# Kernel tuning notes

Hardware: AMD Instinct MI355X
Metric: run time of the kernel (lower is better)

The kernel has to match this reference:

```python
"""Hybrid streaming-encoder trunk: DEPTH layers of parallel head groups (Hymba-style).

Each layer: h = RMSNorm(x); one combined input projection h @ w_in whose columns are
partitioned into three head groups that all read the same normalised input:
  A) Mamba-2 SSD group (8 heads x 64, 2 B/C groups, state 128, causal depthwise conv on x/B/C,
     chunked SSD scan, SiLU(z) gate + grouped gated RMSNorm),
  B) RWKV-7 time-mixing group (4 heads x 64, token shift, low-rank data-dependent decay and
     in-context learning rate, generalised delta-rule vector-valued state, GroupNorm, bonus, SiLU gate),
  C) memory cross-attention group (4 heads x 64 into 256 memory tokens, SiLU gate).
Group outputs are concatenated (512 + 256 + 256 = D_MODEL) -> one output projection -> RMSNorm
(sandwich post-norm) -> residual add. Memory keys/values are projected once and shared by all layers.

Inputs:  x (BATCH, SEQ, D_MODEL), mem (BATCH, 256, D_MODEL), plus parameters.
Output:  (BATCH, SEQ, D_MODEL).
"""
import jax, jax.numpy as jnp
from jax import lax

D_MODEL = 1024
BATCH = 1
SEQ = 16384
DEPTH = 4

CHUNK = 64
MEM_LEN = 256
D_MIX = D_MODEL
HEAD_DIM = 64
SSM_WIDTH = D_MIX // 2
SSM_HEADS = SSM_WIDTH // HEAD_DIM
SSM_GROUPS = 2
SSM_STATE = 128
CONV_WIDTH = 4
CONV_DIM = SSM_WIDTH + 2 * SSM_GROUPS * SSM_STATE
SSM_IN = CONV_DIM + SSM_WIDTH + SSM_HEADS
RWKV_WIDTH = D_MIX // 4
RWKV_HEADS = RWKV_WIDTH // HEAD_DIM
DECAY_LORA = 64
AAA_LORA = 64
RWKV_IN = 4 * RWKV_WIDTH + DECAY_LORA + AAA_LORA
XATTN_WIDTH = D_MIX - SSM_WIDTH - RWKV_WIDTH
XATTN_HEADS = XATTN_WIDTH // HEAD_DIM
XATTN_IN = 2 * XATTN_WIDTH
IN_WIDTH = SSM_IN + RWKV_IN + XATTN_IN
NORM_EPS = 1e-6
LNX_EPS = 64e-5
L2_EPS = 1e-12


def rmsnorm(x, w):
    xf = x.astype(jnp.float32)
    y = xf * lax.rsqrt(jnp.mean(xf * xf, axis=-1, keepdims=True) + NORM_EPS)
    return (y * w.astype(jnp.float32)).astype(x.dtype)


def causal_dwconv(u, w, b):
    L = u.shape[1]
    up = jnp.pad(u, ((0, 0), (CONV_WIDTH - 1, 0), (0, 0)))
    out = b
    for j in range(CONV_WIDTH):
        out = out + up[:, j:j + L, :] * w[j]
    return out


def ssd_chunked(xs, dt, A, Bg, Cg):
    """Mamba-2 SSD. xs (b,l,h,p), dt (b,l,h), A (h,), Bg/Cg (b,l,g,n); float32."""
    b, l, h, p = xs.shape
    g, n = Bg.shape[2], Bg.shape[3]
    nc = l // CHUNK
    rep = h // g
    Bh = jnp.repeat(Bg, rep, axis=2).reshape(b, nc, CHUNK, h, n)
    Ch = jnp.repeat(Cg, rep, axis=2).reshape(b, nc, CHUNK, h, n)
    xdt = (xs * dt[..., None]).reshape(b, nc, CHUNK, h, p)
    a_cs = jnp.cumsum((dt * A).reshape(b, nc, CHUNK, h), axis=2)
    seg = a_cs[:, :, :, None, :] - a_cs[:, :, None, :, :]
    causal = jnp.tril(jnp.ones((CHUNK, CHUNK), dtype=bool))[None, None, :, :, None]
    decay_qs = jnp.exp(jnp.where(causal, seg, -jnp.inf))
    scores = jnp.einsum('bcqhn,bcshn->bcqsh', Ch, Bh) * decay_qs
    y_diag = jnp.einsum('bcqsh,bcshp->bcqhp', scores, xdt)
    decay_to_end = jnp.exp(a_cs[:, :, -1:, :] - a_cs)
    states = jnp.einsum('bcqhn,bcqhp->bchpn', Bh * decay_to_end[..., None], xdt)
    chunk_decay = jnp.exp(a_cs[:, :, -1, :])

    def step(carry, inp):
        st, dec = inp
        return carry * dec[:, :, None, None] + st, carry

    init = jnp.zeros((b, h, p, n), jnp.float32)
    _, prev = lax.scan(step, init, (jnp.moveaxis(states, 1, 0), jnp.moveaxis(chunk_decay, 1, 0)))
    prev = jnp.moveaxis(prev, 0, 1)
    y_off = jnp.einsum('bcqhn,bchpn->bcqhp', Ch * jnp.exp(a_cs)[..., None], prev)
    return (y_diag + y_off).reshape(b, l, h, p)


def mamba2_group(u, conv_w, conv_b, dt_bias, a_log, d_skip, norm_w):
    b, l, _ = u.shape
    xbc = jax.nn.silu(causal_dwconv(u[..., :CONV_DIM], conv_w, conv_b)).astype(jnp.float32)
    z = u[..., CONV_DIM:CONV_DIM + SSM_WIDTH].astype(jnp.float32)
    dt_raw = u[..., CONV_DIM + SSM_WIDTH:].astype(jnp.float32)
    xs = xbc[..., :SSM_WIDTH].reshape(b, l, SSM_HEADS, HEAD_DIM)
    Bg = xbc[..., SSM_WIDTH:SSM_WIDTH + SSM_GROUPS * SSM_STATE].reshape(b, l, SSM_GROUPS, SSM_STATE)
    Cg = xbc[..., SSM_WIDTH + SSM_GROUPS * SSM_STATE:].reshape(b, l, SSM_GROUPS, SSM_STATE)
    dt = jax.nn.softplus(dt_raw + dt_bias.astype(jnp.float32))
    A = -jnp.exp(a_log.astype(jnp.float32))
    y = ssd_chunked(xs, dt, A, Bg, Cg) + d_skip.astype(jnp.float32)[:, None] * xs
    y = y.reshape(b, l, SSM_WIDTH) * jax.nn.silu(z)
    yg = y.reshape(b, l, SSM_GROUPS, SSM_WIDTH // SSM_GROUPS)
    yg = yg * lax.rsqrt(jnp.mean(yg * yg, axis=-1, keepdims=True) + NORM_EPS)
    y = yg.reshape(b, l, SSM_WIDTH) * norm_w.astype(jnp.float32)
    return y.astype(u.dtype)


def rwkv7_recurrence(r, w, k, v, a_vec, b_vec):
    """S_t = S_{t-1} (diag(w_t) + a_t^T b_t) + v_t^T k_t ; y_t = S_t r_t. Inputs (b,l,h,d) float32."""
    b, l, h, d = r.shape

    def step(S, inp):
        r_t, w_t, k_t, v_t, a_t, b_t = inp
        sa = jnp.einsum('bhij,bhj->bhi', S, a_t)
        S = S * w_t[:, :, None, :] + sa[..., None] * b_t[:, :, None, :] + v_t[..., None] * k_t[:, :, None, :]
        return S, jnp.einsum('bhij,bhj->bhi', S, r_t)

    S0 = jnp.zeros((b, h, d, d), jnp.float32)
    xs = (jnp.moveaxis(r, 1, 0), jnp.moveaxis(w, 1, 0), jnp.moveaxis(k, 1, 0),
          jnp.moveaxis(v, 1, 0), jnp.moveaxis(a_vec, 1, 0), jnp.moveaxis(b_vec, 1, 0))
    _, ys = lax.scan(step, S0, xs)
    return jnp.moveaxis(ys, 0, 1)


def rwkv7_group(u, mu, w0, w2, a0, a2, k_k, k_a, r_k, lnx_w, lnx_b):
    b, l, _ = u.shape
    prev = jnp.pad(u, ((0, 0), (1, 0), (0, 0)))[:, :l, :]
    us = (u + (prev - u) * mu).astype(jnp.float32)
    W = RWKV_WIDTH
    r, k, v, g = us[..., :W], us[..., W:2 * W], us[..., 2 * W:3 * W], us[..., 3 * W:4 * W]
    w_lat = us[..., 4 * W:4 * W + DECAY_LORA]
    a_lat = us[..., 4 * W + DECAY_LORA:]
    w_log = -jax.nn.softplus(-(w0.astype(jnp.float32) + jnp.tanh(w_lat) @ w2.astype(jnp.float32))) - 0.5
    decay = jnp.exp(-jnp.exp(w_log))
    a = jax.nn.sigmoid(a0.astype(jnp.float32) + a_lat @ a2.astype(jnp.float32))
    kk = (k * k_k.astype(jnp.float32)).reshape(b, l, RWKV_HEADS, HEAD_DIM)
    kk = kk / jnp.maximum(jnp.sqrt(jnp.sum(kk * kk, axis=-1, keepdims=True)), L2_EPS)
    k = k * (1.0 + (a - 1.0) * k_a.astype(jnp.float32))
    hs = lambda t: t.reshape(b, l, RWKV_HEADS, HEAD_DIM)
    rh, kh, vh, ah = hs(r), hs(k), hs(v), hs(a)
    y = rwkv7_recurrence(rh, hs(decay), kh, vh, -kk, kk * ah)
    mean = jnp.mean(y, axis=-1, keepdims=True)
    var = jnp.mean(jnp.square(y - mean), axis=-1, keepdims=True)
    y = (y - mean) * lax.rsqrt(var + LNX_EPS)
    y = y * lnx_w.astype(jnp.float32).reshape(RWKV_HEADS, HEAD_DIM) \
        + lnx_b.astype(jnp.float32).reshape(RWKV_HEADS, HEAD_DIM)
    bonus = jnp.sum(rh * kh * r_k.astype(jnp.float32), axis=-1, keepdims=True) * vh
    y = (y + bonus).reshape(b, l, W) * jax.nn.silu(g)
    return y.astype(u.dtype)


def memory_xattn_group(u, mem_k, mem_v):
    b, l, _ = u.shape
    q = u[..., :XATTN_WIDTH].reshape(b, l, XATTN_HEADS, HEAD_DIM)
    g = u[..., XATTN_WIDTH:]
    s = jnp.einsum('blhd,bmhd->bhlm', q.astype(jnp.float32), mem_k.astype(jnp.float32)) * (HEAD_DIM ** -0.5)
    p = jax.nn.softmax(s, axis=-1)
    o = jnp.einsum('bhlm,bmhd->blhd', p, mem_v.astype(jnp.float32)).reshape(b, l, XATTN_WIDTH)
    return (o * jax.nn.silu(g.astype(jnp.float32))).astype(u.dtype)


def setup_inputs(seed: int = 0) -> dict:
    key = jax.random.key(seed)
    ks = jax.random.split(key, 24)
    f32 = jnp.float32
    nrm = lambda k, shape, scale: jax.random.normal(k, shape, f32) * scale
    dt = jnp.exp(jax.random.uniform(ks[8], (DEPTH, SSM_HEADS), f32)
                 * (jnp.log(0.1) - jnp.log(0.001)) + jnp.log(0.001))
    return {
        "x": nrm(ks[0], (BATCH, SEQ, D_MODEL), 1.0),
        "mem": nrm(ks[1], (BATCH, MEM_LEN, D_MODEL), 1.0),
        "mem_norm_w": 1.0 + nrm(ks[2], (D_MODEL,), 0.02),
        "w_mem_kv": nrm(ks[3], (D_MODEL, 2 * XATTN_WIDTH), D_MODEL ** -0.5),
        "pre_norm_w": 1.0 + nrm(ks[4], (DEPTH, D_MODEL), 0.02),
        "w_in": nrm(ks[5], (DEPTH, D_MODEL, IN_WIDTH), D_MODEL ** -0.5),
        "conv_w": nrm(ks[6], (DEPTH, CONV_WIDTH, CONV_DIM), 0.5),
        "conv_b": nrm(ks[7], (DEPTH, CONV_DIM), 0.02),
        "dt_bias": dt + jnp.log(-jnp.expm1(-dt)),
        "a_log": jnp.log(jax.random.uniform(ks[9], (DEPTH, SSM_HEADS), f32, 1.0, 16.0)),
        "d_skip": 1.0 + nrm(ks[10], (DEPTH, SSM_HEADS), 0.1),
        "ssm_norm_w": 1.0 + nrm(ks[11], (DEPTH, SSM_WIDTH), 0.02),
        "shift_mu": jax.random.uniform(ks[12], (DEPTH, RWKV_IN), f32),
        "w0": jax.random.uniform(ks[13], (DEPTH, RWKV_WIDTH), f32, -4.0, 1.0),
        "w2": nrm(ks[14], (DEPTH, DECAY_LORA, RWKV_WIDTH), 0.1),
        "a0": nrm(ks[15], (DEPTH, RWKV_WIDTH), 0.1),
        "a2": nrm(ks[16], (DEPTH, AAA_LORA, RWKV_WIDTH), 0.3 * AAA_LORA ** -0.5),
        "k_k": 0.85 + nrm(ks[17], (DEPTH, RWKV_WIDTH), 0.02),
        "k_a": 1.0 + nrm(ks[18], (DEPTH, RWKV_WIDTH), 0.02),
        "r_k": nrm(ks[19], (DEPTH, RWKV_HEADS, HEAD_DIM), 0.1),
        "lnx_w": 1.0 + nrm(ks[20], (DEPTH, RWKV_WIDTH), 0.02),
        "lnx_b": nrm(ks[21], (DEPTH, RWKV_WIDTH), 0.02),
        "w_out": nrm(ks[22], (DEPTH, D_MIX, D_MODEL), D_MIX ** -0.5),
        "post_norm_w": 1.0 + nrm(ks[23], (DEPTH, D_MODEL), 0.02),
    }


def reference(x, mem, mem_norm_w, w_mem_kv, pre_norm_w, w_in, conv_w, conv_b, dt_bias, a_log,
              d_skip, ssm_norm_w, shift_mu, w0, w2, a0, a2, k_k, k_a, r_k, lnx_w, lnx_b,
              w_out, post_norm_w):
    b = mem.shape[0]
    kv = rmsnorm(mem, mem_norm_w) @ w_mem_kv
    mem_k = kv[..., :XATTN_WIDTH].reshape(b, MEM_LEN, XATTN_HEADS, HEAD_DIM)
    mem_v = kv[..., XATTN_WIDTH:].reshape(b, MEM_LEN, XATTN_HEADS, HEAD_DIM)
    for i in range(DEPTH):
        h = rmsnorm(x, pre_norm_w[i])
        u = h @ w_in[i]
        y_ssm = mamba2_group(u[..., :SSM_IN], conv_w[i], conv_b[i], dt_bias[i], a_log[i],
                             d_skip[i], ssm_norm_w[i])
        y_rwkv = rwkv7_group(u[..., SSM_IN:SSM_IN + RWKV_IN], shift_mu[i], w0[i], w2[i], a0[i],
                             a2[i], k_k[i], k_a[i], r_k[i], lnx_w[i], lnx_b[i])
        y_mem = memory_xattn_group(u[..., SSM_IN + RWKV_IN:], mem_k, mem_v)
        y = jnp.concatenate([y_ssm, y_rwkv, y_mem], axis=-1)
        x = x + rmsnorm(y @ w_out[i], post_norm_w[i])
    return x
```

## Files before the change

kernel.hip:

```cpp
#include <hip/hip_runtime.h>
#include <cstdio>
#include <cstdint>

__device__ __forceinline__ int otid() { int t = threadIdx.x; asm volatile("" : "+v"(t)); return t; }
namespace pg8 {
#define PG8_LAS __attribute__((address_space(3)))
typedef unsigned short bf16_t;
typedef short bf16x8 __attribute__((ext_vector_type(8)));
typedef float f32x4 __attribute__((ext_vector_type(4)));
typedef unsigned u32x4 __attribute__((ext_vector_type(4)));
constexpr int BM = 256, BK = 64, HALF = 128, HTB = HALF * BK * 2  , STAGE_BYTES = 8 * HTB, NXCD = 8, WGM = 8;

__host__ __device__ __forceinline__ int lds_byte(int r, int c) { const int st = (r >> 4) * 2 + (c >> 5), rr = r & 15, cc = c & 31, ob = rr * 64 + cc * 2; return st * 1024 + (ob ^ (((ob >> 9) & 1) << 5)); }
__host__ __device__ __forceinline__ void stage_rc(int b, int& R, int& C) { const int st = b / 1024, sb = b % 1024, swz = sb ^ (((sb >> 9) & 1) << 5); R = (st >> 1) * 16 + swz / 64; C = (st & 1) * 32 + (swz % 64) / 2; }
__host__ __device__ __forceinline__ int perm32(int rho) { const int n = rho >> 4, i = rho & 15; return 8 * (i >> 2) + 4 * n + (i & 3); }

struct Unit { int pm, pn; };
struct Gemm { const bf16_t* A; const bf16_t* Bt; int M, N, K; };

struct StaticOrder {
    int nM, nN, nwg, G, c;
    __host__ __device__ void init(int M, int N, int G_, int c_) { nM = M / BM; nN = N / BM; nwg = nM * nN; G = G_; c = c_; }
    __host__ __device__ bool next(int i, Unit& u) const {
        const long L = (long)i * G + c; if (L >= nwg) return false;
        int wgid = (int)L; { const int q = nwg / NXCD, r = nwg % NXCD, xcd = wgid % NXCD, off = wgid / NXCD; wgid = (xcd < r ? xcd * (q + 1) : r * (q + 1) + (xcd - r) * q) + off; }
        const int nig = WGM * nN, gid = wgid / nig, fm = gid * WGM, gsz = (nM - fm) < WGM ? (nM - fm) : WGM;
        u.pm = fm + ((wgid % nig) % gsz); u.pn = (wgid % nig) / gsz; return true;
    }
    __device__ __forceinline__ void a_ready(const Unit&) const {}
    __device__ __forceinline__ void done(const Unit&) const {}
};


__device__ __forceinline__ unsigned cvt_pk_bf16(float lo, float hi) { unsigned r; asm volatile("v_cvt_pk_bf16_f32 %0, %1, %2" : "=v"(r) : "v"(lo), "v"(hi)); return r; }
struct EpiBf16 {
    static constexpr bool PERM = true, AFTER_DRAIN = false;
    bf16_t* O; int ldc;
    __device__ __forceinline__ void operator()(const f32x4 (&acc)[2][2][4][2], const Unit& u, int wr, int wc, int fr, int fq) const {
        const int row0 = u.pm * BM + wr * 64 + fr; const int col0 = u.pn * BM + wc * 32 + 8 * fq;
#pragma unroll
        for (int ai = 0; ai < 2; ++ai)
#pragma unroll
            for (int m = 0; m < 4; ++m) { bf16_t* rowp = O + (size_t)(row0 + ai * HALF + m * 16) * ldc + col0;
#pragma unroll
                for (int bj = 0; bj < 2; ++bj) { const f32x4 v0 = acc[ai][bj][m][0], v1 = acc[ai][bj][m][1];
                    u32x4 w; w.x = cvt_pk_bf16(v0[0], v0[1]); w.y = cvt_pk_bf16(v0[2], v0[3]); w.z = cvt_pk_bf16(v1[0], v1[1]); w.w = cvt_pk_bf16(v1[2], v1[3]);
                    *(u32x4*)(rowp + bj * HALF) = w; } }
    }
};
struct EpiF32 {
    static constexpr bool PERM = false, AFTER_DRAIN = false;
    float* C; int ldc;
    __device__ __forceinline__ void operator()(const f32x4 (&acc)[2][2][4][2], const Unit& u, int wr, int wc, int fr, int fq) const {
        const int row0 = u.pm * BM + wr * 64 + fr, col0 = u.pn * BM + wc * 32 + 4 * fq;
#pragma unroll
        for (int ai = 0; ai < 2; ++ai)
#pragma unroll
            for (int m = 0; m < 4; ++m) { float* rowp = C + (size_t)(row0 + ai * HALF + m * 16) * ldc + col0;
#pragma unroll
                for (int bj = 0; bj < 2; ++bj)
#pragma unroll
                    for (int n = 0; n < 2; ++n) *(f32x4*)(rowp + bj * HALF + n * 16) = acc[ai][bj][m][n]; }
    }
};

template <class Epi, class Sched, bool ALIGN_EPI = false, bool SP2 = false>
__device__ __forceinline__ void gemm_phase(PG8_LAS unsigned char* lds, const Gemm g, const Sched& S, const Epi& E) {
    const int tid = otid(), wid = __builtin_amdgcn_readfirstlane(tid >> 6), lane = tid & 63, wr = wid >> 2, wc = wid & 3, fr = lane & 15, fq = lane >> 4;
    const int K = g.K, nt = K / BK;
    unsigned voffA[2], voffB[2];
#pragma unroll
    for (int i = 0; i < 2; ++i) { int R, C; stage_rc(tid * 16 + i * 8192, R, C); const int Rb = Epi::PERM ? ((R & ~31) + perm32(R & 31)) : R;
        voffA[i] = (unsigned)(R * K + C) * 2u; voffB[i] = (unsigned)(Rb * K + C) * 2u; }
    const size_t kstep = (size_t)(BK * 2);
    const size_t hstep = (size_t)HALF * K * 2;
    const size_t tstep = 2 * hstep;
    const unsigned ldsw = (unsigned)wid * 1024u;
    const int aoff = lds_byte(wr * 64 + fr, fq * 8), boff = lds_byte(wc * 32 + fr, fq * 8);
#define PG8_SA(b, h) (((b) * 2 + (h)) * HTB)
#define PG8_SB(b, h) ((4 + (b) * 2 + (h)) * HTB)
#define PG8_STAGE(bufoff, gbase, voff) do { _Pragma("unroll") for (int _i = 0; _i < 2; ++_i) \
        __builtin_amdgcn_global_load_lds((const unsigned*)((const char*)(gbase) + (voff)[_i]), (PG8_LAS unsigned*)(lds + (bufoff) + ldsw + _i * 8192), 16, 0, 0); } while (0)
#define PG8_LDA(dst, b, h) do { _Pragma("unroll") for (int m = 0; m < 4; ++m) _Pragma("unroll") for (int k = 0; k < 2; ++k) dst[m][k] = *(const PG8_LAS bf16x8*)(lds + PG8_SA(b, h) + aoff + m * 2048 + k * 1024); } while (0)
#define PG8_LDB(dst, b, h) do { _Pragma("unroll") for (int n = 0; n < 2; ++n) _Pragma("unroll") for (int k = 0; k < 2; ++k) dst[n][k] = *(const PG8_LAS bf16x8*)(lds + PG8_SB(b, h) + boff + n * 2048 + k * 1024); } while (0)
#define PG8_MMA(ai, bj, At, Bt) do { __builtin_amdgcn_s_setprio(1); _Pragma("unroll") for (int m = 0; m < 4; ++m) _Pragma("unroll") for (int n = 0; n < 2; ++n) _Pragma("unroll") for (int k = 0; k < 2; ++k) \
        acc[ai][bj][m][n] = __builtin_amdgcn_mfma_f32_16x16x32_bf16(Bt[n][k], At[m][k], acc[ai][bj][m][n], 0, 0, 0); __builtin_amdgcn_s_setprio(0); } while (0)
#define PG8_WAIT_V(n) asm volatile("s_waitcnt vmcnt(" #n ")" ::: "memory")
#define PG8_WAIT_L(n) asm volatile("s_waitcnt lgkmcnt(" #n ")" ::: "memory")
#define PG8_BAR __builtin_amdgcn_s_barrier()
#define PG8_SCHED __builtin_amdgcn_sched_barrier(0)
    Unit cur, nxt; int ui = 0;
    if (!S.next(0, cur)) return;
    f32x4 acc[2][2][4][2];
#pragma unroll
    for (int a = 0; a < 2; ++a)
#pragma unroll
        for (int b = 0; b < 2; ++b)
#pragma unroll
            for (int m = 0; m < 4; ++m)
#pragma unroll
                for (int n = 0; n < 2; ++n) acc[a][b][m][n] = (f32x4){0.f, 0.f, 0.f, 0.f};
    bf16x8 At[4][2], B0[2][2], B1[2][2];
    const char* cA = (const char*)g.A + (size_t)cur.pm * tstep; const char* cB = (const char*)g.Bt + (size_t)cur.pn * tstep;
    S.a_ready(cur);
    if constexpr (SP2) {
        PG8_STAGE(PG8_SB(0, 0), cB, voffB); PG8_STAGE(PG8_SB(0, 1), cB + hstep, voffB); PG8_STAGE(PG8_SA(0, 0), cA, voffA); PG8_STAGE(PG8_SA(0, 1), cA + hstep, voffA);
        if (wr == 1) PG8_BAR;
        PG8_WAIT_V(2); PG8_BAR;
        PG8_STAGE(PG8_SB(1, 0), cB + kstep, voffB); PG8_STAGE(PG8_SA(1, 0), cA + kstep, voffA); PG8_STAGE(PG8_SB(1, 1), cB + hstep + kstep, voffB);
        PG8_WAIT_V(6); PG8_BAR;
    } else {
        PG8_STAGE(PG8_SB(0, 0), cB, voffB); PG8_STAGE(PG8_SA(0, 0), cA, voffA); PG8_STAGE(PG8_SB(0, 1), cB + hstep, voffB); PG8_STAGE(PG8_SA(0, 1), cA + hstep, voffA);
        if (wr == 1) PG8_BAR;
        PG8_WAIT_V(4); PG8_BAR;
        PG8_STAGE(PG8_SB(1, 0), cB + kstep, voffB); PG8_STAGE(PG8_SA(1, 0), cA + kstep, voffA); PG8_STAGE(PG8_SB(1, 1), cB + hstep + kstep, voffB);
        PG8_WAIT_V(6); PG8_BAR;
    }
    for (;;) {
        const bool has_next = S.next(ui + 1, nxt);
        const char* nA = has_next ? (const char*)g.A + (size_t)nxt.pm * tstep : cA; const char* nB = has_next ? (const char*)g.Bt + (size_t)nxt.pn * tstep : cB;
        for (int t = 0; t < nt; t += 2) {
            const bool last = (t == nt - 2);
            const char* a1 = cA + (size_t)(t + 1) * kstep;
            const char* a2 = last ? nA : cA + (size_t)(t + 2) * kstep; const char* b2 = last ? nB : cB + (size_t)(t + 2) * kstep;
            const char* a3 = a2 + kstep; const char* b3 = b2 + kstep;
            if (last && has_next) S.a_ready(nxt);
            if constexpr (SP2) {
            PG8_LDB(B0, 0, 0); PG8_LDB(B1, 0, 1); PG8_SCHED; PG8_LDA(At, 0, 0); PG8_STAGE(PG8_SA(1, 1), a1 + hstep, voffA);
            PG8_WAIT_V(8); PG8_WAIT_L(0); PG8_BAR; PG8_MMA(0, 0, At, B0); PG8_MMA(0, 1, At, B1); PG8_BAR; PG8_SCHED;
            PG8_LDA(At, 0, 1); PG8_STAGE(PG8_SB(0, 0), b2, voffB); PG8_STAGE(PG8_SB(0, 1), b2 + hstep, voffB); PG8_STAGE(PG8_SA(0, 0), a2, voffA);
            PG8_WAIT_V(8); PG8_WAIT_L(0); PG8_BAR; PG8_MMA(1, 0, At, B0); PG8_MMA(1, 1, At, B1); PG8_BAR; PG8_SCHED;
            PG8_LDB(B0, 1, 0); PG8_LDB(B1, 1, 1); PG8_SCHED; PG8_LDA(At, 1, 0); PG8_STAGE(PG8_SA(0, 1), a2 + hstep, voffA);
            PG8_WAIT_V(8); PG8_WAIT_L(0); PG8_BAR; PG8_MMA(0, 0, At, B0); PG8_MMA(0, 1, At, B1); PG8_BAR; PG8_SCHED;
            PG8_LDA(At, 1, 1); PG8_STAGE(PG8_SB(1, 0), b3, voffB); PG8_STAGE(PG8_SB(1, 1), b3 + hstep, voffB); PG8_STAGE(PG8_SA(1, 0), a3, voffA);
            PG8_WAIT_V(8); PG8_WAIT_L(0); PG8_BAR; PG8_MMA(1, 0, At, B0); PG8_MMA(1, 1, At, B1); PG8_BAR; PG8_SCHED;
            } else {
            PG8_LDB(B0, 0, 0); PG8_SCHED; PG8_LDA(At, 0, 0); PG8_STAGE(PG8_SA(1, 1), a1 + hstep, voffA);
            PG8_WAIT_L(8); PG8_BAR; PG8_WAIT_L(0); PG8_MMA(0, 0, At, B0); PG8_BAR; PG8_SCHED;
            PG8_LDB(B1, 0, 1); PG8_STAGE(PG8_SB(0, 0), b2, voffB);
            PG8_BAR; PG8_WAIT_L(0); PG8_MMA(0, 1, At, B1); PG8_BAR;
            PG8_LDA(At, 0, 1); PG8_STAGE(PG8_SA(0, 0), a2, voffA);
            PG8_BAR; PG8_WAIT_L(0); PG8_MMA(1, 0, At, B0); PG8_BAR; PG8_SCHED;
            PG8_STAGE(PG8_SB(0, 1), b2 + hstep, voffB);
            PG8_WAIT_V(6); PG8_BAR; PG8_MMA(1, 1, At, B1); PG8_BAR;
            PG8_LDB(B0, 1, 0); PG8_SCHED; PG8_LDA(At, 1, 0); PG8_STAGE(PG8_SA(0, 1), a2 + hstep, voffA);
            PG8_WAIT_L(8); PG8_BAR; PG8_WAIT_L(0); PG8_MMA(0, 0, At, B0); PG8_BAR; PG8_SCHED;
            PG8_LDB(B1, 1, 1); PG8_STAGE(PG8_SB(1, 0), b3, voffB);
            PG8_BAR; PG8_WAIT_L(0); PG8_MMA(0, 1, At, B1); PG8_BAR;
            PG8_LDA(At, 1, 1); PG8_STAGE(PG8_SA(1, 0), a3, voffA);
            PG8_BAR; PG8_WAIT_L(0); PG8_MMA(1, 0, At, B0); PG8_BAR; PG8_SCHED;
            PG8_STAGE(PG8_SB(1, 1), b3 + hstep, voffB);
            PG8_WAIT_V(6); PG8_BAR; PG8_MMA(1, 1, At, B1); PG8_BAR;
            }
        }
        if constexpr (ALIGN_EPI) { if (wr == 0) PG8_BAR; }
        if constexpr (!Epi::AFTER_DRAIN) { E(acc, cur, wr, wc, fr, fq); S.done(cur); }
        if (!has_next) break;
#pragma unroll
        for (int a = 0; a < 2; ++a)
#pragma unroll
            for (int b = 0; b < 2; ++b)
#pragma unroll
                for (int m = 0; m < 4; ++m)
#pragma unroll
                    for (int n = 0; n < 2; ++n) acc[a][b][m][n] = (f32x4){0.f, 0.f, 0.f, 0.f};
        cur = nxt; cA = nA; cB = nB; ++ui;
        if constexpr (ALIGN_EPI) { if (wr == 1) PG8_BAR; }
    }
    PG8_WAIT_V(0);
    if constexpr (!ALIGN_EPI) { if (wr == 0) PG8_BAR; }
    PG8_BAR;
    if constexpr (Epi::AFTER_DRAIN) { E.fused(acc, cur, wr, wc, fr, fq, lds, wid, lane); S.done(cur); }
#undef PG8_SA
#undef PG8_SB
#undef PG8_STAGE
#undef PG8_LDA
#undef PG8_LDB
#undef PG8_MMA
#undef PG8_WAIT_V
#undef PG8_WAIT_L
#undef PG8_BAR
#undef PG8_SCHED
}
}

constexpr int M = 16384, D = 1024, DEPTH = 4, NU = 3328, NWIN = 3208, NCHUNK = 256;
constexpr int MEM_LEN = 256;
constexpr int C_XS = 0, C_B = 512, C_C = 768, C_Z = 1024, C_R = 1536, C_K = 1792, C_V = 2048, C_G = 2304, C_WL = 2560, C_AL = 2624, C_DT = 2688, C_Q = 2816, C_GX = 3072;
constexpr float NORM_EPS = 1e-6f, LNX_EPS = 64e-5f;

#define LAS __attribute__((address_space(3)))
#define GAS __attribute__((address_space(1)))
typedef unsigned short bf16;
typedef short bf16x8 __attribute__((ext_vector_type(8)));
typedef float f32x4 __attribute__((ext_vector_type(4)));

typedef __bf16 bf16v2_t __attribute__((ext_vector_type(2)));
__device__ __forceinline__ unsigned cvt2bf(float lo, float hi) { bf16v2_t v; v[0] = (__bf16)lo; v[1] = (__bf16)hi; return __builtin_bit_cast(unsigned, v); }
__device__ __forceinline__ unsigned f2bf(float f) { return cvt2bf(f, 0.f) & 0xffffu; }
__device__ __forceinline__ float bf2f(unsigned b) { return __uint_as_float(b << 16); }
__device__ __forceinline__ float us2f(short s) { return bf2f((unsigned)(unsigned short)s); }
typedef unsigned u32x2 __attribute__((ext_vector_type(2)));
typedef unsigned u32x4v __attribute__((ext_vector_type(4)));
__device__ __forceinline__ u32x2 pack4(float a, float b, float c, float d) { u32x2 o; o.x = cvt2bf(a, b); o.y = cvt2bf(c, d); return o; }
__device__ __forceinline__ bf16x8 pack8(const float (&v)[8]) { const u32x4v t = (u32x4v){cvt2bf(v[0], v[1]), cvt2bf(v[2], v[3]), cvt2bf(v[4], v[5]), cvt2bf(v[6], v[7])}; return __builtin_bit_cast(bf16x8, t); }
__device__ __forceinline__ float wave_sum(float v) {
#pragma unroll
    for (int o = 1; o < 64; o <<= 1) v += __shfl_xor(v, o);
    return v;
}
__device__ __forceinline__ float silu_f(float x) { return x * __builtin_amdgcn_rcpf(1.f + __expf(-x)); }
__device__ __forceinline__ float softplus_f(float x) { return fmaxf(x, 0.f) + __logf(1.f + __expf(-fabsf(x))); }
__device__ __forceinline__ float sigmoid_f(float x) { return __builtin_amdgcn_rcpf(1.f + __expf(-x)); }

__device__ __forceinline__ bf16x8 ld_frag(const LAS bf16* base, int ld, int row0, int k0, int lane) {
    return *(const LAS bf16x8*)(base + (row0 + (lane & 15)) * ld + k0 + (lane >> 4) * 8);
}
#define MFMA16(a, b, c) __builtin_amdgcn_mfma_f32_16x16x32_bf16((a), (b), (c), 0, 0, 0)

#define XB_TMO      128
#define XB_XCNT(j)  (256  + 64 * (j))
#define XB_XSUB(j)  (1280 + 64 * (j))
#define XB_XGEN(j)  (2304 + 64 * (j))
#define XB_TOP      3328
#define XB_TOPGEN   3392
#define XCD_BAR_WORDS 3456
#define XB_SPIN_CAP (1u << 22)

__device__ __forceinline__ unsigned xb_ld(unsigned* p)              { return __hip_atomic_load(p, __ATOMIC_RELAXED, __HIP_MEMORY_SCOPE_AGENT); }
__device__ __forceinline__ unsigned xb_add(unsigned* p, unsigned v) { return __hip_atomic_fetch_add(p, v, __ATOMIC_RELAXED, __HIP_MEMORY_SCOPE_AGENT); }
__device__ __forceinline__ unsigned xb_xcc_id() { return (unsigned)__builtin_amdgcn_s_getreg((3 << 11) | 20) & 0xFu; }
#define XB_SPIN(cond, bar) do { unsigned _sp = 0; while (cond) { __builtin_amdgcn_s_sleep(1); \
    if ((++_sp & 255u) == 0u) { if (xb_ld(&(bar)[XB_TMO])) break; if (_sp > XB_SPIN_CAP) { atomicAdd(&(bar)[XB_TMO], 1u); break; } } } } while (0)

struct XcdBarrier {
    unsigned* bar; unsigned x;
    volatile LAS unsigned* st;
};

__device__ __forceinline__ XcdBarrier xcd_barrier_post(unsigned* bar, volatile LAS unsigned* st) {
    XcdBarrier b; b.bar = bar; b.x = xb_xcc_id(); b.st = st;
    if (otid() == 0) (void)xb_add(&bar[XB_XCNT(b.x)], 1u);
    return b;
}
__device__ __forceinline__ void xcd_barrier_complete(unsigned* bar, unsigned x, unsigned& nloc, unsigned& nx) {
    const unsigned G = gridDim.x * gridDim.y * gridDim.z;
    unsigned sum, cnt, mine, sp = 0u;
    for (;;) {
        sum = 0u; cnt = 0u; mine = 0u;
#pragma unroll
        for (unsigned j = 0; j < 16; ++j) { const unsigned c = xb_ld(&bar[XB_XCNT(j)]); sum += c; cnt += (c > 0u) ? 1u : 0u; }
        mine = xb_ld(&bar[XB_XCNT(x)]);
        if (sum == G) break;
        __builtin_amdgcn_s_sleep(1);
        if ((++sp & 255u) == 0u) { if (xb_ld(&bar[XB_TMO])) break; if (sp > XB_SPIN_CAP) { atomicAdd(&bar[XB_TMO], 1u); break; } }
    }
    nloc = mine > 0u ? mine : 1u; nx = cnt > 0u ? cnt : 1u;
}

__device__ __forceinline__ void xcd_barrier(const XcdBarrier& b) {
    asm volatile("s_waitcnt vmcnt(0)" ::: "memory");
    __syncthreads();
    if (otid() == 0) {
        unsigned* bar = b.bar;
        __builtin_amdgcn_s_waitcnt(0);
        unsigned nloc = b.st[0], nx = b.st[1];
        if (nloc == 0u) { xcd_barrier_complete(bar, b.x, nloc, nx); b.st[0] = nloc; b.st[1] = nx; }
        const unsigned old = xb_add(&bar[XB_XSUB(b.x)], 1u);
        const unsigned gen = old / nloc;
        if (old + 1u == (gen + 1u) * nloc) {
            __builtin_amdgcn_fence(__ATOMIC_RELEASE, "agent");
            asm volatile("s_waitcnt vmcnt(0)" ::: "memory");
            const unsigned og = xb_add(&bar[XB_TOP], 1u);
            const unsigned tg = og / nx;
            if (og + 1u == (tg + 1u) * nx) xb_add(&bar[XB_TOPGEN], 1u);
            else XB_SPIN(xb_ld(&bar[XB_TOPGEN]) == tg, bar);
            __builtin_amdgcn_fence(__ATOMIC_ACQUIRE, "agent");
            xb_add(&bar[XB_XGEN(b.x)], 1u);
            asm volatile("s_waitcnt vmcnt(0)" ::: "memory");
        } else {
            XB_SPIN(xb_ld(&bar[XB_XGEN(b.x)]) == gen, bar);
            __builtin_amdgcn_fence(__ATOMIC_ACQUIRE, "agent");
            asm volatile("s_waitcnt vmcnt(0)" ::: "memory");
        }
    }
    __syncthreads();
}


struct Params {
    const float *x, *mem, *mem_norm_w, *w_mem_kv, *pre_norm_w, *w_in, *conv_w, *conv_b, *dt_bias, *a_log, *d_skip, *ssm_norm_w,
                *shift_mu, *w0, *w2, *a0, *a2, *k_k, *k_a, *r_k, *lnx_w, *lnx_b, *w_out, *post_norm_w;
    float* out;
    unsigned char* ws;
};
constexpr size_t MiB = 1u << 20;
constexpr size_t WS_CTL = 0, WS_WIN = 1 * MiB, WS_WOUT = 27 * MiB, WS_KV = 35 * MiB, WS_H = 36 * MiB, WS_U = 68 * MiB, WS_R = 172 * MiB, WS_END = 256 * MiB;
constexpr size_t WS_W2T = WS_KV + 256 * 1024;
constexpr size_t WS_ST = WS_R, WS_CD = WS_R + 32 * MiB, WS_BS = WS_CD + 65536;
constexpr size_t WS_Q1 = WS_R + 34 * MiB, WS_Y0 = WS_R + 42 * MiB, WS_PCT = WS_R + 50 * MiB, WS_GC = WS_R + 58 * MiB, WS_S0 = WS_R + 66 * MiB, WS_PGT = WS_R + 74 * MiB, WS_GG = WS_R + 75 * MiB;
static_assert(WS_GG + 64 * 8192 <= WS_END && WS_BS + (size_t)16384 * 16 <= WS_Q1, "ws map");


constexpr size_t WS_PB = 128 * 1024;
constexpr int PB_PRENW = 1024, PB_CONVW = 5120, PB_CONVB = 21504, PB_DTB = 25600, PB_ALOG = 25632, PB_DSKIP = 25664, PB_SSMNW = 25728, PB_MU = 27776, PB_W0 = 32384, PB_W2 = 33408,
              PB_A0 = 98944, PB_A2 = 99968, PB_KK = 165504, PB_KA = 166528, PB_RK = 167552, PB_LNW = 168576, PB_LNB = 169600, PB_POSTNW = 170624, PB_END = 174720;
static_assert(WS_PB + (size_t)PB_END * 4 <= 1 * MiB, "blob inside the control MiB");
#define PBP(P, off) ((const float*)((P).ws + WS_PB) + (off))
__device__ __forceinline__ int win_src_col(int n) {
    if (n < 1536) return n;
    if (n < 2560) return n + 8;
    if (n < 2816) { const int j = n - 2560; if (j < 64) return 2568 + j; if (j < 128) return 2632 + (j - 64); if (j < 136) return 1536 + (j - 128); return -1; }
    return n - 120;
}
template <bool WIN>
__device__ __forceinline__ void transpose_tile(const float* src, int src_ld, bf16* dst, int K, int n0, int k0, LAS float* scr) {
    const int tx = otid() & 63, ty = otid() >> 6;
    const int sc = WIN ? win_src_col(n0 + tx) : (n0 + tx);
#pragma unroll
    for (int kk = ty; kk < 64; kk += 8) scr[kk * 65 + tx] = sc >= 0 ? src[(size_t)(k0 + kk) * src_ld + sc] : 0.f;
    __syncthreads();
#pragma unroll
    for (int nn = ty; nn < 64; nn += 8) dst[(size_t)(n0 + nn) * K + k0 + tx] = (bf16)f2bf(scr[tx * 65 + nn]);
    __syncthreads();
}
__device__ __forceinline__ void stage_prep_weights(const Params& P, LAS unsigned char* lds, int item) {
    LAS float* scr = (LAS float*)lds;
    constexpr int T_IN = (NU / 64) * (D / 64);
    constexpr int T_OUT = (D / 64) * (D / 64);
    if (item < DEPTH * T_IN) { const int l = item / T_IN, r = item % T_IN, nb = r / 16, kb = r % 16;
        transpose_tile<true>(P.w_in + (size_t)l * D * NWIN, NWIN, (bf16*)(P.ws + WS_WIN) + (size_t)l * NU * D, D, nb * 64, kb * 64, scr); }
    else { const int it = item - DEPTH * T_IN; const int l = it / T_OUT, r = it % T_OUT, nb = r / 16, kb = r % 16;
        transpose_tile<false>(P.w_out + (size_t)l * D * D, D, (bf16*)(P.ws + WS_WOUT) + (size_t)l * D * D, D, nb * 64, kb * 64, scr); }
}
constexpr int N_PREP_ITEMS = DEPTH * ((NU / 64) * (D / 64) + (D / 64) * (D / 64));


__device__ __forceinline__ void stage_blob(const Params& P, int gtid, int gthreads) {
    float* pb = (float*)(P.ws + WS_PB);
#define CPY(src, off, n) for (int i = gtid; i < (n); i += gthreads) pb[(off) + i] = (src)[i];
    CPY(P.mem_norm_w, 0, 1024) CPY(P.pre_norm_w, PB_PRENW, 4096) CPY(P.conv_w, PB_CONVW, 16384) CPY(P.conv_b, PB_CONVB, 4096) CPY(P.dt_bias, PB_DTB, 32) CPY(P.a_log, PB_ALOG, 32) CPY(P.d_skip, PB_DSKIP, 32)
    CPY(P.ssm_norm_w, PB_SSMNW, 2048) CPY(P.shift_mu, PB_MU, 4608) CPY(P.w0, PB_W0, 1024) CPY(P.w2, PB_W2, 65536) CPY(P.a0, PB_A0, 1024) CPY(P.a2, PB_A2, 65536) CPY(P.k_k, PB_KK, 1024) CPY(P.k_a, PB_KA, 1024)
    CPY(P.r_k, PB_RK, 1024) CPY(P.lnx_w, PB_LNW, 1024) CPY(P.lnx_b, PB_LNB, 1024) CPY(P.post_norm_w, PB_POSTNW, 4096)
#undef CPY
    bf16* wi = (bf16*)(P.ws + WS_W2T);
    for (int i = gtid; i < 65536; i += gthreads) { const int j = i & 63, ch = (i >> 6) & 63, h = (i >> 12) & 3, l = i >> 14;
        wi[i] = (bf16)f2bf(P.w2[((size_t)l * 64 + j) * 256 + h * 64 + ch]); wi[65536 + i] = (bf16)f2bf(P.a2[((size_t)l * 64 + j) * 256 + h * 64 + ch]); }
}
__device__ __forceinline__ void stage_memkv(const Params& P, LAS unsigned char* lds, int m) {
    LAS float* xs = (LAS float*)lds; LAS float* red = xs + 1024;
    const int tid = otid();
    const float v0 = P.mem[(size_t)m * D + tid], v1 = P.mem[(size_t)m * D + 512 + tid];
    float s = wave_sum(v0 * v0 + v1 * v1);
    if ((tid & 63) == 0) red[tid >> 6] = s;
    __syncthreads();
    float tot = 0.f;
#pragma unroll
    for (int w = 0; w < 8; ++w) tot += red[w];
    const float rstd = rsqrtf(tot * (1.f / D) + NORM_EPS);
    xs[tid] = v0 * rstd * P.mem_norm_w[tid]; xs[512 + tid] = v1 * rstd * P.mem_norm_w[512 + tid];
    __syncthreads();
    float acc = 0.f;
#pragma unroll 8
    for (int k = 0; k < D; ++k) acc += xs[k] * P.w_mem_kv[(size_t)k * 512 + tid];
    {   const int hh = (tid >> 6) & 3, d = tid & 63;
        if (tid < 256) ((bf16*)(P.ws + WS_KV))[(size_t)(hh * 256 + m) * 64 + d] = (bf16)f2bf(acc);
        else ((bf16*)(P.ws + WS_KV) + 65536)[(size_t)(hh * 64 + d) * 256 + m] = (bf16)f2bf(acc); }
    __syncthreads();
}

__device__ __forceinline__ void prenorm_row(const float* xrow, const float* w, bf16* orow, int lane) {
    const f32x4* xr = (const f32x4*)xrow + lane; const f32x4* wr = (const f32x4*)w + lane;
    f32x4 v[4]; float s = 0.f;
#pragma unroll
    for (int j = 0; j < 4; ++j) { v[j] = xr[64 * j]; s += (v[j].x * v[j].x + v[j].y * v[j].y) + (v[j].z * v[j].z + v[j].w * v[j].w); }
    const float rstd = rsqrtf(wave_sum(s) * (1.f / D) + NORM_EPS);
    unsigned long long* o8 = (unsigned long long*)orow + lane;
#pragma unroll
    for (int j = 0; j < 4; ++j) { const f32x4 ww = wr[64 * j];
        const unsigned lo = f2bf(v[j].x * rstd * ww.x) | (f2bf(v[j].y * rstd * ww.y) << 16), hi = f2bf(v[j].z * rstd * ww.z) | (f2bf(v[j].w * rstd * ww.w) << 16);
        o8[64 * j] = (unsigned long long)lo | ((unsigned long long)hi << 32); }
}
__device__ __forceinline__ void post_row(const float* orow, const float* xin, const float* pw, float* xout, const float* nw, bf16* hrow, int lane) {
    const f32x4* orr = (const f32x4*)orow + lane; const f32x4* xr = (const f32x4*)xin + lane; const f32x4* pr = (const f32x4*)pw + lane;
    f32x4 v[4]; float s = 0.f;
#pragma unroll
    for (int j = 0; j < 4; ++j) { v[j] = orr[64 * j]; s += (v[j].x * v[j].x + v[j].y * v[j].y) + (v[j].z * v[j].z + v[j].w * v[j].w); }
    const float rstd = rsqrtf(wave_sum(s) * (1.f / D) + NORM_EPS);
    float s2 = 0.f;
#pragma unroll
    for (int j = 0; j < 4; ++j) { const f32x4 xx = xr[64 * j], pp = pr[64 * j]; v[j] = xx + v[j] * rstd * pp; s2 += (v[j].x * v[j].x + v[j].y * v[j].y) + (v[j].z * v[j].z + v[j].w * v[j].w);
        ((f32x4*)xout + lane)[64 * j] = v[j]; }
    if (hrow) {
        const float rstd2 = rsqrtf(wave_sum(s2) * (1.f / D) + NORM_EPS);
        const f32x4* wr = (const f32x4*)nw + lane; unsigned long long* o8 = (unsigned long long*)hrow + lane;
#pragma unroll
        for (int j = 0; j < 4; ++j) { const f32x4 ww = wr[64 * j];
            const unsigned lo = f2bf(v[j].x * rstd2 * ww.x) | (f2bf(v[j].y * rstd2 * ww.y) << 16), hi = f2bf(v[j].z * rstd2 * ww.z) | (f2bf(v[j].w * rstd2 * ww.w) << 16);
            o8[64 * j] = (unsigned long long)lo | ((unsigned long long)hi << 32); }
    }
}

constexpr int XA_KLD = 72, XA_VLD = 264;
constexpr int XA_LDS = (256 * XA_KLD + 64 * XA_VLD) * 2;
__device__ __forceinline__ void stage_xattn(const Params& P, LAS unsigned char* lds, int item) {
    const int tid = otid(), lane = tid & 63, wave = tid >> 6, quad = lane >> 4, l15 = lane & 15;
    const int tile = item >> 2, h = item & 3, t0 = tile * 256;
    LAS bf16* Ks = (LAS bf16*)lds; LAS bf16* VT = Ks + 256 * XA_KLD;
    const bf16* KB = (const bf16*)(P.ws + WS_KV) + (size_t)h * 256 * 64; const bf16* VB = (const bf16*)(P.ws + WS_KV) + 65536 + (size_t)h * 64 * 256;
    const bf16* U = (const bf16*)(P.ws + WS_U); bf16* Y = (bf16*)(P.ws + WS_H);
    u32x4v kp[4], vp[4];
#pragma unroll
    for (int i = 0; i < 4; ++i) { const int e = tid + i * 512; kp[i] = *(const u32x4v*)(KB + e * 8); vp[i] = *(const u32x4v*)(VB + e * 8); }
    bf16x8 qf[2][2]; u32x2 gx[2][4];
#pragma unroll
    for (int rb = 0; rb < 2; ++rb) { const bf16* up = U + (size_t)(t0 + wave * 32 + rb * 16 + l15) * NU + h * 64;
#pragma unroll
        for (int s_ = 0; s_ < 2; ++s_) qf[rb][s_] = *(const bf16x8*)(up + C_Q + s_ * 32 + quad * 8);
#pragma unroll
        for (int db = 0; db < 4; ++db) gx[rb][db] = *(const u32x2*)(up + C_GX + db * 16 + quad * 4); }
#pragma unroll
    for (int i = 0; i < 4; ++i) { const int e = tid + i * 512;
        *(LAS u32x4v*)(Ks + (e >> 3) * XA_KLD + (e & 7) * 8) = kp[i]; *(LAS u32x4v*)(VT + (e >> 5) * XA_VLD + (e & 31) * 8) = vp[i]; }
    __syncthreads();
#pragma unroll
    for (int rb = 0; rb < 2; ++rb) {
        f32x4 acc[16];
#pragma unroll
        for (int mb = 0; mb < 16; ++mb) { acc[mb] = (f32x4){0.f, 0.f, 0.f, 0.f};
#pragma unroll
            for (int s_ = 0; s_ < 2; ++s_) acc[mb] = MFMA16(ld_frag(Ks, XA_KLD, mb * 16, s_ * 32, lane), qf[rb][s_], acc[mb]); }
        float m_ = -3.0e38f;
#pragma unroll
        for (int mb = 0; mb < 16; ++mb)
#pragma unroll
            for (int r = 0; r < 4; ++r) { acc[mb][r] *= 0.125f; m_ = fmaxf(m_, acc[mb][r]); }
        m_ = fmaxf(m_, __shfl_xor(m_, 16)); m_ = fmaxf(m_, __shfl_xor(m_, 32));
        float sm = 0.f; u32x2 pk[16];
#pragma unroll
        for (int mb = 0; mb < 16; ++mb) { float p[4];
#pragma unroll
            for (int r = 0; r < 4; ++r) { p[r] = __expf(acc[mb][r] - m_); sm += p[r]; }
            pk[mb] = pack4(p[0], p[1], p[2], p[3]); }
        sm += __shfl_xor(sm, 16); sm += __shfl_xor(sm, 32);
        f32x4 o4[4];
#pragma unroll
        for (int db = 0; db < 4; ++db) o4[db] = (f32x4){0.f, 0.f, 0.f, 0.f};
#pragma unroll
        for (int ks = 0; ks < 8; ++ks) {
            bf16x8 pb; { const u32x4v t4 = (u32x4v){pk[2 * ks].x, pk[2 * ks].y, pk[2 * ks + 1].x, pk[2 * ks + 1].y}; pb = __builtin_bit_cast(bf16x8, t4); }
#pragma unroll
            for (int db = 0; db < 4; ++db) { const LAS bf16* vpn = VT + (db * 16 + l15) * XA_VLD + ks * 32 + quad * 4;
                const u32x2 v0 = *(const LAS u32x2*)vpn, v1 = *(const LAS u32x2*)(vpn + 16);
                const u32x4v t4 = (u32x4v){v0.x, v0.y, v1.x, v1.y};
                o4[db] = MFMA16(__builtin_bit_cast(bf16x8, t4), pb, o4[db]); } }
        const float inv = 1.f / sm; const int t = t0 + wave * 32 + rb * 16 + l15;
#pragma unroll
        for (int db = 0; db < 4; ++db) { const u32x2 g = gx[rb][db];
            *(u32x2*)(Y + (size_t)t * D + 768 + h * 64 + db * 16 + quad * 4) = pack4(o4[db][0] * inv * silu_f(bf2f(g.x & 0xffffu)), o4[db][1] * inv * silu_f(bf2f(g.x >> 16)),
                                                                                   o4[db][2] * inv * silu_f(bf2f(g.y & 0xffffu)), o4[db][3] * inv * silu_f(bf2f(g.y >> 16))); }
        __builtin_amdgcn_sched_barrier(0);
    }
    __syncthreads();
}

__device__ __forceinline__ void conv8x8(const bf16* U, int ts, int col, const float* cw, const float* cb, float (&o)[8][8]) {
    bf16x8 rows[11];
#pragma unroll
    for (int i = 0; i < 11; ++i) { const int tt = ts - 3 + i; rows[i] = (bf16x8){0, 0, 0, 0, 0, 0, 0, 0}; if (tt >= 0) rows[i] = *(const bf16x8*)(U + (size_t)tt * NU + col); }
    float w[4][8], b[8];
#pragma unroll
    for (int k = 0; k < 8; ++k) { b[k] = cb[col + k];
#pragma unroll
        for (int j = 0; j < 4; ++j) w[j][k] = cw[j * 1024 + col + k]; }
#pragma unroll
    for (int tok = 0; tok < 8; ++tok)
#pragma unroll
        for (int k = 0; k < 8; ++k) {
            const float a = b[k] + w[0][k] * us2f(rows[tok][k]) + w[1][k] * us2f(rows[tok + 1][k]) + w[2][k] * us2f(rows[tok + 2][k]) + w[3][k] * us2f(rows[tok + 3][k]);
            o[tok][k] = silu_f(a); }
}
__device__ __forceinline__ void ssd_dt(const Params& P, int l, int g, float raw, LAS float* dtS, LAS float* acS, int tid) {
    if (tid < 256) { const int hh = tid >> 6, q = tid & 63, h = g * 4 + hh;
        const float dt = softplus_f(raw + PBP(P, PB_DTB)[l * 8 + h]);
        const float A = -__expf(PBP(P, PB_ALOG)[l * 8 + h]);
        float v = dt * A;
#pragma unroll
        for (int o = 1; o < 64; o <<= 1) { const float t = __shfl_up(v, o); if (q >= o) v += t; }
        dtS[hh * 64 + q] = dt; acS[hh * 64 + q] = v; }
}
constexpr int S1_LDS = 2048 + (4 * 64 * 72 + 128 * 72) * 2;
__device__ __forceinline__ void stage_ssd_s1(const Params& P, int l, LAS unsigned char* lds, int item) {
    const int tid = otid(), lane = tid & 63, wave = tid >> 6, quad = lane >> 4, l15 = lane & 15;
    const int c = item >> 1, g = item & 1, t0 = c * 64;
    LAS float* dtS = (LAS float*)lds; LAS float* acS = dtS + 256; LAS bf16* XT = (LAS bf16*)(lds + 2048); LAS bf16* BT = XT + 4 * 64 * 72;
    const bf16* U = (const bf16*)(P.ws + WS_U);
    const float raw = tid < 256 ? bf2f(U[(size_t)(t0 + (tid & 63)) * NU + C_DT + g * 4 + (tid >> 6)]) : 0.f;
    const int tseg = tid & 7, cg = tid >> 3; const bool isx = cg < 32;
    const int j0 = isx ? cg * 8 : (cg - 32) * 8, col = isx ? C_XS + g * 256 + j0 : C_B + g * 128 + j0;
    float o[8][8];
    if (tid < 384) conv8x8(U, t0 + tseg * 8, col, PBP(P, PB_CONVW) + (size_t)l * 4 * 1024, PBP(P, PB_CONVB) + l * 1024, o);
    ssd_dt(P, l, g, raw, dtS, acS, tid);
    __syncthreads();
    if (tid < 384) {
        const int hh = j0 >> 6, p0 = j0 & 63;
        float sc[8];
#pragma unroll
        for (int tok = 0; tok < 8; ++tok) { const int q = tseg * 8 + tok; sc[tok] = isx ? dtS[hh * 64 + q] * __expf(acS[hh * 64 + 63] - acS[hh * 64 + q]) : 1.f; }
        LAS bf16* dst = isx ? XT + (hh * 64 + p0) * 72 + tseg * 8 : BT + j0 * 72 + tseg * 8;
#pragma unroll
        for (int k = 0; k < 8; ++k) { float v[8];
#pragma unroll
            for (int tok = 0; tok < 8; ++tok) v[tok] = o[tok][k] * sc[tok];
            *(LAS bf16x8*)(dst + k * 72) = pack8(v); }
    }
    __syncthreads();
    { const int hh = wave >> 1, nh = wave & 1, h = g * 4 + hh;
        bf16* ST = (bf16*)(P.ws + WS_ST) + ((size_t)(c * 8 + h) * 64) * 128;
#pragma unroll
        for (int pb = 0; pb < 4; ++pb)
#pragma unroll
            for (int nb = 0; nb < 4; ++nb) { f32x4 acc = (f32x4){0.f, 0.f, 0.f, 0.f};
#pragma unroll
                for (int ks = 0; ks < 2; ++ks) acc = MFMA16(ld_frag(BT, 72, nh * 64 + nb * 16, ks * 32, lane), ld_frag(XT + hh * 64 * 72, 72, pb * 16, ks * 32, lane), acc);
                *(u32x2*)(ST + (size_t)(pb * 16 + l15) * 128 + nh * 64 + nb * 16 + quad * 4) = pack4(acc[0], acc[1], acc[2], acc[3]); }
        if (tid < 4) ((float*)(P.ws + WS_CD))[c * 8 + g * 4 + tid] = __expf(acS[tid * 64 + 63]);
    }
    __syncthreads();
}
__device__ __forceinline__ void stage_ssd_scan(const Params& P, LAS unsigned char* lds, int blk) {
    const int tid = otid(), pi = tid & 63, seg = tid >> 6;
    LAS float* cdS = (LAS float*)lds; LAS float* segL = cdS + 256; LAS float* segD = segL + 8 * 128;
    bf16* ST = (bf16*)(P.ws + WS_ST); const float* CD = (const float*)(P.ws + WS_CD);
    const int e0 = blk * 128 + pi * 2, h = (blk * 128) >> 13;
    if (tid < 256) cdS[tid] = CD[tid * 8 + h];
    unsigned v[32];
#pragma unroll
    for (int k = 0; k < 32; ++k) v[k] = *(const unsigned*)(ST + (size_t)(seg * 32 + k) * 65536 + e0);
    __syncthreads();
    float L0 = 0.f, L1 = 0.f, Dt = 1.f;
#pragma unroll
    for (int k = 0; k < 32; ++k) { const float d = cdS[seg * 32 + k]; L0 = L0 * d + bf2f(v[k] & 0xffffu); L1 = L1 * d + bf2f(v[k] >> 16); Dt *= d; }
    segL[seg * 128 + pi * 2] = L0; segL[seg * 128 + pi * 2 + 1] = L1; if (pi == 0) segD[seg] = Dt;
    __syncthreads();
    float c0 = 0.f, c1 = 0.f;
    for (int s2 = 0; s2 < seg; ++s2) { const float d = segD[s2]; c0 = c0 * d + segL[s2 * 128 + pi * 2]; c1 = c1 * d + segL[s2 * 128 + pi * 2 + 1]; }
#pragma unroll
    for (int k = 0; k < 32; ++k) { const float d = cdS[seg * 32 + k]; const unsigned o = f2bf(c0) | (f2bf(c1) << 16);
        c0 = c0 * d + bf2f(v[k] & 0xffffu); c1 = c1 * d + bf2f(v[k] >> 16);
        *(unsigned*)(ST + (size_t)(seg * 32 + k) * 65536 + e0) = o; }
    __syncthreads();
}
constexpr int S3_LDS = 3072 + (2 * 64 * 136 + 4 * 64 * 72 + 8 * 32 * 72) * 2;
__device__ __forceinline__ void stage_ssd_s3(const Params& P, int l, LAS unsigned char* lds, int item) {
    const int tid = otid(), lane = tid & 63, wave = tid >> 6, quad = lane >> 4, l15 = lane & 15;
    const int c = item >> 1, g = item & 1, t0 = c * 64;
    LAS float* dtS = (LAS float*)lds; LAS float* acS = dtS + 256; LAS float* red = acS + 256;
    LAS bf16* Cn = (LAS bf16*)(lds + 3072); LAS bf16* Bn = Cn + 64 * 136; LAS bf16* XT = Bn + 64 * 136; LAS bf16* SCw = XT + 4 * 64 * 72 + wave * 32 * 72;
    const bf16* U = (const bf16*)(P.ws + WS_U); bf16* Y = (bf16*)(P.ws + WS_H);
    const int hh = wave >> 1, qh = wave & 1, h = g * 4 + hh;
    const float raw = tid < 256 ? bf2f(U[(size_t)(t0 + (tid & 63)) * NU + C_DT + g * 4 + (tid >> 6)]) : 0.f;
    u32x2 zz[2][4];
#pragma unroll
    for (int qb = 0; qb < 2; ++qb)
#pragma unroll
        for (int pb = 0; pb < 4; ++pb) zz[qb][pb] = *(const u32x2*)(U + (size_t)(t0 + qh * 32 + qb * 16 + l15) * NU + C_Z + h * 64 + pb * 16 + quad * 4);
    {
        const int tseg = tid & 7, cg = tid >> 3; const int kind = cg < 32 ? 0 : (cg < 48 ? 1 : 2);
        const int j0 = kind == 0 ? cg * 8 : (kind == 1 ? (cg - 32) * 8 : (cg - 48) * 8);
        const int col = kind == 0 ? C_XS + g * 256 + j0 : (kind == 1 ? C_B + g * 128 + j0 : C_C + g * 128 + j0);
        float o[8][8];
        conv8x8(U, t0 + tseg * 8, col, PBP(P, PB_CONVW) + (size_t)l * 4 * 1024, PBP(P, PB_CONVB) + l * 1024, o);
        ssd_dt(P, l, g, raw, dtS, acS, tid);
        __syncthreads();
        if (kind == 0) { const int hh2 = j0 >> 6, p0 = j0 & 63;
#pragma unroll
            for (int k = 0; k < 8; ++k) { float v[8];
#pragma unroll
                for (int tok = 0; tok < 8; ++tok) v[tok] = o[tok][k] * dtS[hh2 * 64 + tseg * 8 + tok];
                *(LAS bf16x8*)(XT + (hh2 * 64 + p0 + k) * 72 + tseg * 8) = pack8(v); }
        } else { LAS bf16* dst = (kind == 1 ? Bn : Cn) + (tseg * 8) * 136 + j0;
#pragma unroll
            for (int tok = 0; tok < 8; ++tok) *(LAS bf16x8*)(dst + tok * 136) = pack8(o[tok]); }
    }
    const bf16* ST = (const bf16*)(P.ws + WS_ST) + ((size_t)(c * 8 + h) * 64) * 128;
    bf16x8 pf[4][4];
#pragma unroll
    for (int pb = 0; pb < 4; ++pb)
#pragma unroll
        for (int ks = 0; ks < 4; ++ks) pf[pb][ks] = *(const bf16x8*)(ST + (size_t)(pb * 16 + l15) * 128 + ks * 32 + quad * 8);
    __syncthreads();
#pragma unroll
    for (int qb = 0; qb < 2; ++qb)
#pragma unroll
        for (int sb = 0; sb < 4; ++sb) { f32x4 acc = (f32x4){0.f, 0.f, 0.f, 0.f};
#pragma unroll
            for (int ks = 0; ks < 4; ++ks) acc = MFMA16(ld_frag(Bn, 136, sb * 16, ks * 32, lane), ld_frag(Cn, 136, qh * 32 + qb * 16, ks * 32, lane), acc);
            const int q = qh * 32 + qb * 16 + l15; const float aq = acS[hh * 64 + q]; float v[4];
#pragma unroll
            for (int r = 0; r < 4; ++r) { const int s_ = sb * 16 + quad * 4 + r; v[r] = (s_ <= q) ? acc[r] * __expf(aq - acS[hh * 64 + s_]) : 0.f; }
            *(LAS u32x2*)(SCw + (qb * 16 + l15) * 72 + sb * 16 + quad * 4) = pack4(v[0], v[1], v[2], v[3]); }
    asm volatile("s_waitcnt lgkmcnt(0)" ::: "memory");
    f32x4 y[2][4];
    float ssq[2] = {0.f, 0.f};
#pragma unroll
    for (int qb = 0; qb < 2; ++qb)
#pragma unroll
        for (int pb = 0; pb < 4; ++pb) { f32x4 yd = (f32x4){0.f, 0.f, 0.f, 0.f}, yo = (f32x4){0.f, 0.f, 0.f, 0.f};
#pragma unroll
            for (int ks = 0; ks < 2; ++ks) yd = MFMA16(ld_frag(XT + hh * 64 * 72, 72, pb * 16, ks * 32, lane), ld_frag(SCw, 72, qb * 16, ks * 32, lane), yd);
#pragma unroll
            for (int ks = 0; ks < 4; ++ks) yo = MFMA16(pf[pb][ks], ld_frag(Cn, 136, qh * 32 + qb * 16, ks * 32, lane), yo);
            const int q = qh * 32 + qb * 16 + l15; const float eq = __expf(acS[hh * 64 + q]), idt = 1.f / dtS[hh * 64 + q], dsk = PBP(P, PB_DSKIP)[l * 8 + h];
            const u32x2 z2 = zz[qb][pb];
#pragma unroll
            for (int r = 0; r < 4; ++r) { const int p = pb * 16 + quad * 4 + r;
                const float xs = bf2f(XT[(hh * 64 + p) * 72 + q]) * idt;
                const unsigned zw = r < 2 ? z2.x : z2.y; const float z = bf2f((r & 1) ? (zw >> 16) : (zw & 0xffffu));
                const float v = (yd[r] + eq * yo[r] + dsk * xs) * silu_f(z);
                y[qb][pb][r] = v; ssq[qb] += v * v; } }
#pragma unroll
    for (int qb = 0; qb < 2; ++qb) { float s_ = ssq[qb]; s_ += __shfl_xor(s_, 16); s_ += __shfl_xor(s_, 32);
        if (quad == 0) red[hh * 64 + qh * 32 + qb * 16 + l15] = s_; }
    __syncthreads();
#pragma unroll
    for (int qb = 0; qb < 2; ++qb) { const int q = qh * 32 + qb * 16 + l15;
        const float tot = red[q] + red[64 + q] + red[128 + q] + red[192 + q]; const float rstd = rsqrtf(tot * (1.f / 256.f) + NORM_EPS);
#pragma unroll
        for (int pb = 0; pb < 4; ++pb) { const int p = pb * 16 + quad * 4; const f32x4 nw = *(const f32x4*)(PBP(P, PB_SSMNW) + l * 512 + h * 64 + p);
            *(u32x2*)(Y + (size_t)(t0 + q) * D + h * 64 + p) = pack4(y[qb][pb][0] * rstd * nw[0], y[qb][pb][1] * rstd * nw[1], y[qb][pb][2] * rstd * nw[2], y[qb][pb][3] * rstd * nw[3]); } }
    __syncthreads();
}

constexpr int RW_AT = 0, RW_RT = 9216, RW_KT = 18432, RW_BT = 27648, RW_VT = 36864, RW_KHT = 46080, RW_BHT = 55296, RW_X1T = 64512, RW_X2T = 73728,
              RW_MAK = 82944, RW_MRK = 92160, RW_MRB = 101376, RW_MAB = 110592, RW_TOT = 128000, RW_WC = 130048, RW_AAF = 130304, RW_END = 146688;
constexpr int RW_RHS2 = RW_KT;
constexpr int RW_LATW = RW_X1T, RW_LATA = RW_X2T, RW_W2T = RW_MAK, RW_A2T = RW_MRK, RW_AWF = RW_MAB;
constexpr int RW_MOFF = RW_AAF, RW_TB = RW_AAF + 9216, RW_RPT = RW_MAK;
__device__ __forceinline__ float tanh_f(float x) { return 1.f - 2.f * __builtin_amdgcn_rcpf(1.f + __expf(2.f * x)); }

__device__ __forceinline__ void stage_rwkv_p1(const Params& P, int l, LAS unsigned char* lds, int pi) {
    const int tid = otid(), lane = tid & 63, wave = __builtin_amdgcn_readfirstlane(tid >> 6), quad = lane >> 4, l15 = lane & 15;
    const int c = pi >> 2, h = pi & 3, t0 = c * 64;
    LAS bf16* At = (LAS bf16*)(lds + RW_AT); LAS bf16* Rt = (LAS bf16*)(lds + RW_RT); LAS bf16* Kt = (LAS bf16*)(lds + RW_KT); LAS bf16* Bt = (LAS bf16*)(lds + RW_BT);
    LAS bf16* VT = (LAS bf16*)(lds + RW_VT); LAS bf16* KhT = (LAS bf16*)(lds + RW_KHT); LAS bf16* BhT = (LAS bf16*)(lds + RW_BHT);
    LAS bf16* X1T = (LAS bf16*)(lds + RW_X1T); LAS bf16* X2T = (LAS bf16*)(lds + RW_X2T);
    LAS bf16* Mak = (LAS bf16*)(lds + RW_MAK); LAS bf16* Mrk = (LAS bf16*)(lds + RW_MRK); LAS bf16* Mrb = (LAS bf16*)(lds + RW_MRB);
    LAS float* Mab = (LAS float*)(lds + RW_MAB); LAS float* RHS2 = (LAS float*)(lds + RW_RHS2);
    LAS float* tot = (LAS float*)(lds + RW_TOT); LAS float* wCs = (LAS float*)(lds + RW_WC); LAS float* aaF = (LAS float*)(lds + RW_AAF); LAS float* awF = (LAS float*)(lds + RW_AWF);
    LAS bf16* latw = (LAS bf16*)(lds + RW_LATW); LAS bf16* lata = (LAS bf16*)(lds + RW_LATA); LAS bf16* w2T = (LAS bf16*)(lds + RW_W2T); LAS bf16* a2T = (LAS bf16*)(lds + RW_A2T);
    LAS bf16* Moff = (LAS bf16*)(lds + RW_MOFF); LAS bf16* Tb = (LAS bf16*)(lds + RW_TB);
    const bf16* U = (const bf16*)(P.ws + WS_U);
    const float* mu = PBP(P, PB_MU) + (size_t)l * 1152;
    const bf16* ucr = U + (size_t)(t0 + (tid >> 3)) * NU + h * 64 + (tid & 7) * 8;
    const bf16x8 cr = *(const bf16x8*)(ucr + C_R), ck = *(const bf16x8*)(ucr + C_K), cv = *(const bf16x8*)(ucr + C_V);
    bf16x8 pr = (bf16x8){0, 0, 0, 0, 0, 0, 0, 0}, pk = pr, pv = pr;
    if (t0 + (tid >> 3) > 0) { pr = *(const bf16x8*)(ucr - NU + C_R); pk = *(const bf16x8*)(ucr - NU + C_K); pv = *(const bf16x8*)(ucr - NU + C_V); }
    {   const int t = tid >> 3, jg = tid & 7, tg = t0 + t;
        const bf16* uc = U + (size_t)tg * NU + C_WL + jg * 8;
        const bf16x8 cw = *(const bf16x8*)uc, ca = *(const bf16x8*)(uc + 64);
        bf16x8 pw = (bf16x8){0, 0, 0, 0, 0, 0, 0, 0}, pa = pw;
        if (tg > 0) { pw = *(const bf16x8*)(uc - NU); pa = *(const bf16x8*)(uc - NU + 64); }
        float ow[8], oa[8];
#pragma unroll
        for (int jj = 0; jj < 8; ++jj) { const int j = jg * 8 + jj;
            const float cv = us2f(cw[jj]), pv = us2f(pw[jj]); ow[jj] = tanh_f(cv + (pv - cv) * mu[1024 + j]);
            const float cv2 = us2f(ca[jj]), pv2 = us2f(pa[jj]); oa[jj] = cv2 + (pv2 - cv2) * mu[1088 + j]; }
        *(LAS bf16x8*)(latw + t * 72 + jg * 8) = pack8(ow); *(LAS bf16x8*)(lata + t * 72 + jg * 8) = pack8(oa);
        const bf16* wt = (const bf16*)(P.ws + WS_W2T) + (size_t)((l * 4 + h) * 64 + t) * 64 + jg * 8;
        *(LAS bf16x8*)(w2T + t * 72 + jg * 8) = *(const bf16x8*)wt; *(LAS bf16x8*)(a2T + t * 72 + jg * 8) = *(const bf16x8*)(wt + 65536);
    }
    __syncthreads();
    {   const int tb = wave & 3; const bool isA = wave >= 4;
        const LAS bf16* Am = isA ? lata : latw; const LAS bf16* Bm = isA ? a2T : w2T; LAS float* Of = isA ? aaF : awF; const int ofs = isA ? 64 : 68;
#pragma unroll
        for (int cb = 0; cb < 4; ++cb) { f32x4 acc = (f32x4){0.f, 0.f, 0.f, 0.f};
#pragma unroll
            for (int ks = 0; ks < 2; ++ks) acc = MFMA16(ld_frag(Am, 72, tb * 16, ks * 32, lane), ld_frag(Bm, 72, cb * 16, ks * 32, lane), acc);
#pragma unroll
            for (int r = 0; r < 4; ++r) Of[(tb * 16 + quad * 4 + r) * ofs + cb * 16 + l15] = acc[r]; }
    }
    __syncthreads();
    {   const int t = tid >> 3, cg = tid & 7, tg = t0 + t, ch0 = cg * 8, gch = h * 64 + ch0;
        float rr[8], k2[8], vv[8], kkn[8], aS[8], lw[8], Lc[8];
        float ss = 0.f, bsum = 0.f;
        float cmr[8], cmk[8], cmv[8], cw0[8], ca0[8], ckk[8], cka[8], crk[8];
#pragma unroll
        for (int q4 = 0; q4 < 2; ++q4) { const int pc4 = l * 256 + gch + q4 * 4;
            const f32x4 m0 = *(const f32x4*)(mu + gch + q4 * 4), m1 = *(const f32x4*)(mu + 256 + gch + q4 * 4), m2 = *(const f32x4*)(mu + 512 + gch + q4 * 4);
            const f32x4 c0 = *(const f32x4*)(PBP(P, PB_W0) + pc4), c1 = *(const f32x4*)(PBP(P, PB_A0) + pc4), c2 = *(const f32x4*)(PBP(P, PB_KK) + pc4), c3 = *(const f32x4*)(PBP(P, PB_KA) + pc4), c4 = *(const f32x4*)(PBP(P, PB_RK) + pc4);
#pragma unroll
            for (int e = 0; e < 4; ++e) { cmr[q4 * 4 + e] = m0[e]; cmk[q4 * 4 + e] = m1[e]; cmv[q4 * 4 + e] = m2[e]; cw0[q4 * 4 + e] = c0[e]; ca0[q4 * 4 + e] = c1[e]; ckk[q4 * 4 + e] = c2[e]; cka[q4 * 4 + e] = c3[e]; crk[q4 * 4 + e] = c4[e]; } }
#pragma unroll
        for (int jj = 0; jj < 8; ++jj) {
            float a_ = us2f(cr[jj]), b_ = us2f(pr[jj]); const float r = a_ + (b_ - a_) * cmr[jj];
            a_ = us2f(ck[jj]); b_ = us2f(pk[jj]); const float k = a_ + (b_ - a_) * cmk[jj];
            a_ = us2f(cv[jj]); b_ = us2f(pv[jj]); const float v = a_ + (b_ - a_) * cmv[jj];
            const float aw = awF[t * 68 + ch0 + jj] + cw0[jj], aa = aaF[t * 64 + ch0 + jj] + ca0[jj];
            lw[jj] = -0.60653066f * sigmoid_f(aw); const float a = sigmoid_f(aa);
            const float kr = k * ckk[jj]; ss += kr * kr; kkn[jj] = kr;
            k2[jj] = k * (1.f + (a - 1.f) * cka[jj]); aS[jj] = a; rr[jj] = r; vv[jj] = v;
            bsum += r * k2[jj] * crk[jj]; Lc[jj] = lw[jj]; }
#pragma unroll
        for (int o = 1; o < 8; o <<= 1) { ss += __shfl_xor(ss, o); bsum += __shfl_xor(bsum, o); }
        const float inv = 1.f / fmaxf(sqrtf(ss), 1e-12f);
        if (cg == 0) ((float*)(P.ws + WS_BS))[(size_t)tg * 4 + h] = bsum;
#pragma unroll
        for (int o = 8; o < 64; o <<= 1)
#pragma unroll
            for (int jj = 0; jj < 8; ++jj) { const float tmp = __shfl_up(Lc[jj], o); if (lane >= o) Lc[jj] += tmp; }
        if ((lane >> 3) == 7) {
#pragma unroll
            for (int jj = 0; jj < 8; ++jj) tot[wave * 64 + ch0 + jj] = Lc[jj]; }
        __syncthreads();
        float oA[8], oR[8], oK[8], oB[8];
#pragma unroll
        for (int jj = 0; jj < 8; ++jj) { float base = 0.f, LC = 0.f;
#pragma unroll
            for (int w2 = 0; w2 < 8; ++w2) { const float tv = tot[w2 * 64 + ch0 + jj]; base += w2 < wave ? tv : 0.f; LC += tv; }
            const float L = Lc[jj] + base; const float kk = kkn[jj] * inv, b = kk * aS[jj];
            const float eL = __expf(L), eiL = __expf(-L), eh = __expf(LC - L);
            oA[jj] = -kk * __expf(L - lw[jj]); oR[jj] = rr[jj] * eL; oK[jj] = k2[jj] * eiL; oB[jj] = b * eiL;
            VT[(ch0 + jj) * 72 + t] = (bf16)f2bf(vv[jj]); KhT[(ch0 + jj) * 72 + t] = (bf16)f2bf(k2[jj] * eh); BhT[(ch0 + jj) * 72 + t] = (bf16)f2bf(b * eh);
            if (t == 63) wCs[ch0 + jj] = __expf(LC); }
        *(LAS bf16x8*)(At + t * 72 + ch0) = pack8(oA); *(LAS bf16x8*)(Rt + t * 72 + ch0) = pack8(oR); *(LAS bf16x8*)(Kt + t * 72 + ch0) = pack8(oK); *(LAS bf16x8*)(Bt + t * 72 + ch0) = pack8(oB);
    }
    __syncthreads();
    {   const int mat = wave >> 1, half = wave & 1;
        const LAS bf16* Am = mat < 2 ? At : Rt; const LAS bf16* Bm = (mat == 0 || mat == 3) ? Bt : Kt;
        LAS bf16* Ob = mat == 1 ? Mak : (mat == 2 ? Mrk : Mrb);
#pragma unroll
        for (int tbi = 0; tbi < 2; ++tbi)
#pragma unroll
            for (int sb = 0; sb < 4; ++sb) { const int tb = half * 2 + tbi; f32x4 acc = (f32x4){0.f, 0.f, 0.f, 0.f};
                if (sb <= tb) {
#pragma unroll
                    for (int ks = 0; ks < 2; ++ks) acc = MFMA16(ld_frag(Am, 72, tb * 16, ks * 32, lane), ld_frag(Bm, 72, sb * 16, ks * 32, lane), acc); }
#pragma unroll
                for (int r = 0; r < 4; ++r) { const int t = tb * 16 + quad * 4 + r, s_ = sb * 16 + l15;
                    const bool keep = mat < 2 ? (s_ < t) : (s_ <= t); const float val = keep ? acc[r] : 0.f;
                    if (mat == 0) { Mab[t * 68 + s_] = val; Moff[t * 72 + s_] = (bf16)(sb < tb ? f2bf(val) : 0u); } else Ob[t * 72 + s_] = (bf16)f2bf(val); } }
    }
    __syncthreads();
    if (wave == 0) {
        for (int e = lane; e < 320; e += 64) *(LAS u32x4v*)(Tb + e * 8) = (u32x4v){0u, 0u, 0u, 0u};
        const int b = quad, cc = l15;
        unsigned ma = (unsigned)(uintptr_t)(Mab + (16 * b) * 68 + 16 * b); asm volatile("" : "+v"(ma)); const LAS float* Mv = (const LAS float*)(uintptr_t)ma;
        float x[16];
#pragma unroll
        for (int t = 0; t < 16; ++t) { float a = t == cc ? 1.f : 0.f;
#pragma unroll
            for (int s_ = 0; s_ < t; ++s_) a += Mv[t * 68 + s_] * x[s_];
            asm volatile("" : "+v"(a) :: "memory");
            x[t] = a; }
#pragma unroll
        for (int t = 0; t < 16; ++t) Tb[(b * 16 + t) * 40 + cc] = (bf16)f2bf(x[t]);
    } else {
        for (int tile = wave - 1; tile < 16; tile += 7) { const int tb = tile >> 2, ib = tile & 3; f32x4 acc = (f32x4){0.f, 0.f, 0.f, 0.f};
#pragma unroll
            for (int ks = 0; ks < 2; ++ks) acc = MFMA16(ld_frag(Mak, 72, tb * 16, ks * 32, lane), ld_frag(VT, 72, ib * 16, ks * 32, lane), acc);
#pragma unroll
            for (int r = 0; r < 4; ++r) RHS2[(tb * 16 + quad * 4 + r) * 68 + ib * 16 + l15] = acc[r]; }
    }
    __syncthreads();
    {   LAS bf16* XTw = (wave < 4 ? X1T : X2T) + (wave & 3) * 16 * 72; LAS bf16* Rp = (LAS bf16*)(lds + RW_RPT) + wave * 512;
        for (int e = lane; e < 144; e += 64) *(LAS u32x4v*)(XTw + e * 8) = (u32x4v){0u, 0u, 0u, 0u};
        *(LAS u32x4v*)(Rp + lane * 8) = (u32x4v){0u, 0u, 0u, 0u};
#pragma unroll
        for (int b = 0; b < 4; ++b) {
            f32x4 acc;
#pragma unroll
            for (int r = 0; r < 4; ++r) { const int t = 16 * b + quad * 4 + r; acc[r] = wave < 4 ? bf2f(At[t * 72 + wave * 16 + l15]) : RHS2[t * 68 + (wave - 4) * 16 + l15]; }
            asm volatile("s_waitcnt lgkmcnt(0)" ::: "memory");
            if (b >= 1) acc = MFMA16(ld_frag(Moff, 72, 16 * b, 0, lane), ld_frag(XTw, 72, 0, 0, lane), acc);
            if (b == 3) acc = MFMA16(ld_frag(Moff, 72, 48, 32, lane), ld_frag(XTw, 72, 0, 32, lane), acc);
            *(LAS u32x2*)(Rp + l15 * 32 + quad * 4) = pack4(acc[0], acc[1], acc[2], acc[3]);
            asm volatile("s_waitcnt lgkmcnt(0)" ::: "memory");
            const f32x4 xb = MFMA16(ld_frag(Tb + b * 640, 40, 0, 0, lane), ld_frag(Rp, 32, 0, 0, lane), ((f32x4){0.f, 0.f, 0.f, 0.f}));
            *(LAS u32x2*)(XTw + l15 * 72 + 16 * b + quad * 4) = pack4(xb[0], xb[1], xb[2], xb[3]);
            asm volatile("s_waitcnt lgkmcnt(0)" ::: "memory");
        }
    }
    __syncthreads();
    {   const int mat = wave >> 1, half = wave & 1;
        bf16* Q1g = (bf16*)(P.ws + WS_Q1) + (size_t)pi * 4096; bf16* Y0g = (bf16*)(P.ws + WS_Y0) + (size_t)pi * 4096;
        bf16* PcTg = (bf16*)(P.ws + WS_PCT) + (size_t)pi * 4096; bf16* Gcg = (bf16*)(P.ws + WS_GC) + (size_t)pi * 4096;
        const LAS bf16* A1 = (mat == 0 || mat == 2) ? X1T : (mat == 1 ? VT : KhT);
        const LAS bf16* B1 = mat == 0 ? Mrb : (mat == 1 ? Mrk : (mat == 2 ? BhT : VT));
        const LAS bf16* A2 = mat == 1 ? X2T : BhT; const LAS bf16* B2 = mat == 1 ? Mrb : X2T;
#pragma unroll
        for (int rbi = 0; rbi < 2; ++rbi)
#pragma unroll
            for (int cb = 0; cb < 4; ++cb) { const int rb = half * 2 + rbi; f32x4 acc = (f32x4){0.f, 0.f, 0.f, 0.f};
#pragma unroll
                for (int ks = 0; ks < 2; ++ks) acc = MFMA16(ld_frag(A1, 72, rb * 16, ks * 32, lane), ld_frag(B1, 72, cb * 16, ks * 32, lane), acc);
                if (mat == 1 || mat == 3) {
#pragma unroll
                    for (int ks = 0; ks < 2; ++ks) acc = MFMA16(ld_frag(A2, 72, rb * 16, ks * 32, lane), ld_frag(B2, 72, cb * 16, ks * 32, lane), acc); }
                const int r0 = rb * 16 + quad * 4, cl = cb * 16 + l15;
                if (mat == 0) { const u32x2 rt = *(const LAS u32x2*)(Rt + cl * 72 + r0);
                    *(u32x2*)(Q1g + cl * 64 + r0) = pack4(acc[0] + bf2f(rt.x & 0xffffu), acc[1] + bf2f(rt.x >> 16), acc[2] + bf2f(rt.y & 0xffffu), acc[3] + bf2f(rt.y >> 16)); }
                else if (mat == 1) *(u32x2*)(Y0g + cl * 64 + r0) = pack4(acc[0], acc[1], acc[2], acc[3]);
                else if (mat == 2) { const float wc = wCs[cl];
                    *(u32x2*)(PcTg + cl * 64 + r0) = pack4(acc[0] + (r0 == cl ? wc : 0.f), acc[1] + (r0 + 1 == cl ? wc : 0.f), acc[2] + (r0 + 2 == cl ? wc : 0.f), acc[3] + (r0 + 3 == cl ? wc : 0.f)); }
                else *(u32x2*)(Gcg + ((cb * 64 + lane) * 4 + rb) * 4) = pack4(acc[0], acc[1], acc[2], acc[3]); }
    }
    __syncthreads();
}

constexpr int CH_PT = 0, CH_SB = 8 * 9216, CH_END = CH_SB + 8 * 2304;
__device__ __forceinline__ void chain_step(f32x4 (&acc)[4], const LAS bf16* PTs, LAS bf16* Sb, const u32x4v (&gf)[2], bool withG, int lane) {
    const int quad = lane >> 4, l15 = lane & 15;
#pragma unroll
    for (int jb = 0; jb < 4; ++jb) *(LAS u32x2*)(Sb + l15 * 72 + jb * 16 + quad * 4) = pack4(acc[jb][0], acc[jb][1], acc[jb][2], acc[jb][3]);
    asm volatile("s_waitcnt lgkmcnt(0)" ::: "memory");
    const bf16x8 b0 = ld_frag(Sb, 72, 0, 0, lane), b1 = ld_frag(Sb, 72, 0, 32, lane);
#pragma unroll
    for (int jb = 0; jb < 4; ++jb) { f32x4 n = (f32x4){0.f, 0.f, 0.f, 0.f};
        if (withG) { const unsigned g0 = gf[jb >> 1][(jb & 1) * 2], g1 = gf[jb >> 1][(jb & 1) * 2 + 1]; n = (f32x4){bf2f(g0 & 0xffffu), bf2f(g0 >> 16), bf2f(g1 & 0xffffu), bf2f(g1 >> 16)}; }
        n = MFMA16(ld_frag(PTs, 72, jb * 16, 0, lane), b0, n); n = MFMA16(ld_frag(PTs, 72, jb * 16, 32, lane), b1, n);
        acc[jb] = n; }
    asm volatile("s_waitcnt lgkmcnt(0)" ::: "memory");
}

__device__ __forceinline__ void stage_rwkv_compose(const Params& P, LAS unsigned char* lds, int task) {
    const int tid = otid(), lane = tid & 63, wave = __builtin_amdgcn_readfirstlane(tid >> 6), quad = lane >> 4, l15 = lane & 15;
    const int gI = task >> 2, h = task & 3, kind = wave >> 2, rb = wave & 3;
    LAS bf16* PTs = (LAS bf16*)(lds + CH_PT); LAS bf16* Sb = (LAS bf16*)(lds + CH_SB) + wave * 16 * 72;
    f32x4 acc[4];
#pragma unroll
    for (int jb = 0; jb < 4; ++jb)
#pragma unroll
        for (int r = 0; r < 4; ++r) acc[jb][r] = (kind == 0 && (jb * 16 + quad * 4 + r) == (rb * 16 + l15)) ? 1.f : 0.f;
    for (int bt = 0; bt < 2; ++bt) {
        const size_t pi0 = (size_t)((gI * 16 + bt * 8) * 4 + h);
        u32x4v pt[8], gf[8][2];
#pragma unroll
        for (int s_ = 0; s_ < 8; ++s_) { pt[s_] = *(const u32x4v*)((const bf16*)(P.ws + WS_PCT) + (pi0 + 4 * s_) * 4096 + tid * 8);
            gf[s_][0] = (u32x4v){0u, 0u, 0u, 0u}; gf[s_][1] = gf[s_][0];
            if (kind == 1) { const bf16* gp = (const bf16*)(P.ws + WS_GC) + (pi0 + 4 * s_) * 4096 + (rb * 64 + lane) * 16; gf[s_][0] = *(const u32x4v*)gp; gf[s_][1] = *(const u32x4v*)(gp + 8); } }
        __syncthreads();
#pragma unroll
        for (int s_ = 0; s_ < 8; ++s_) *(LAS u32x4v*)(PTs + s_ * 4608 + (tid >> 3) * 72 + (tid & 7) * 8) = pt[s_];
        __syncthreads();
#pragma unroll
        for (int s_ = 0; s_ < 8; ++s_) chain_step(acc, PTs + s_ * 4608, Sb, gf[s_], kind == 1, lane);
    }
    if (kind == 0) { bf16* PgTg = (bf16*)(P.ws + WS_PGT) + (size_t)task * 4096;
#pragma unroll
        for (int jb = 0; jb < 4; ++jb)
#pragma unroll
            for (int r = 0; r < 4; ++r) PgTg[(jb * 16 + quad * 4 + r) * 64 + rb * 16 + l15] = (bf16)f2bf(acc[jb][r]);
    } else { bf16* Ggg = (bf16*)(P.ws + WS_GG) + (size_t)task * 4096;
#pragma unroll
        for (int jb = 0; jb < 4; ++jb) *(u32x2*)(Ggg + ((rb * 64 + lane) * 4 + jb) * 4) = pack4(acc[jb][0], acc[jb][1], acc[jb][2], acc[jb][3]); }
    __syncthreads();
}

__device__ __forceinline__ void stage_rwkv_chain(const Params& P, LAS unsigned char* lds, int task) {
    const int tid = otid(), lane = tid & 63, wave = __builtin_amdgcn_readfirstlane(tid >> 6);
    const int gI = task >> 2, h = task & 3, rb = wave & 3, nsteps = gI + 16;
    LAS bf16* PTs = (LAS bf16*)(lds + CH_PT); LAS bf16* Sb = (LAS bf16*)(lds + CH_SB) + wave * 16 * 72;
    f32x4 acc[4];
#pragma unroll
    for (int jb = 0; jb < 4; ++jb) acc[jb] = (f32x4){0.f, 0.f, 0.f, 0.f};
    for (int s0 = 0; s0 < nsteps; s0 += 8) {
        u32x4v pt[8], gf[8][2];
#pragma unroll
        for (int s_ = 0; s_ < 8; ++s_) { const int sg = s0 + s_;
            pt[s_] = (u32x4v){0u, 0u, 0u, 0u}; gf[s_][0] = pt[s_]; gf[s_][1] = pt[s_];
            if (sg < nsteps) {
                const bool grp = sg < gI; const size_t idx = grp ? (size_t)(sg * 4 + h) : (size_t)((gI * 16 + sg - gI) * 4 + h);
                const bf16* ptp = (const bf16*)(P.ws + (grp ? WS_PGT : WS_PCT)) + idx * 4096; const bf16* gp = (const bf16*)(P.ws + (grp ? WS_GG : WS_GC)) + idx * 4096 + (rb * 64 + lane) * 16;
                pt[s_] = *(const u32x4v*)(ptp + tid * 8);
                if (wave < 4) { gf[s_][0] = *(const u32x4v*)gp; gf[s_][1] = *(const u32x4v*)(gp + 8); } } }
        __syncthreads();
#pragma unroll
        for (int s_ = 0; s_ < 8; ++s_) *(LAS u32x4v*)(PTs + s_ * 4608 + (tid >> 3) * 72 + (tid & 7) * 8) = pt[s_];
        __syncthreads();
        if (wave < 4) {
#pragma unroll
            for (int s_ = 0; s_ < 8; ++s_) { const int sg = s0 + s_;
                if (sg < nsteps) {
                    if (sg >= gI) {
                        const int quad = lane >> 4, l15 = lane & 15;
#pragma unroll
                        for (int jb = 0; jb < 4; ++jb) *(LAS u32x2*)(Sb + l15 * 72 + jb * 16 + quad * 4) = pack4(acc[jb][0], acc[jb][1], acc[jb][2], acc[jb][3]);
                        asm volatile("s_waitcnt lgkmcnt(0)" ::: "memory");
                        bf16* S0g = (bf16*)(P.ws + WS_S0) + (size_t)((gI * 16 + sg - gI) * 4 + h) * 4096 + (rb * 16 + (lane >> 2)) * 64 + (lane & 3) * 16;
                        const LAS bf16* sp = Sb + (lane >> 2) * 72 + (lane & 3) * 16;
                        *(u32x4v*)S0g = *(const LAS u32x4v*)sp; *(u32x4v*)(S0g + 8) = *(const LAS u32x4v*)(sp + 8);
                        asm volatile("s_waitcnt lgkmcnt(0)" ::: "memory"); }
                    chain_step(acc, PTs + s_ * 4608, Sb, gf[s_], true, lane); } }
        }
    }
    __syncthreads();
}

__device__ __forceinline__ void stage_rwkv_y(const Params& P, int l, int wt, int lane) {
    const int pi = wt >> 2, tb = wt & 3, c = pi >> 2, h = pi & 3, quad = lane >> 4, l15 = lane & 15;
    const bf16* S0g = (const bf16*)(P.ws + WS_S0) + (size_t)pi * 4096; const bf16* Q1g = (const bf16*)(P.ws + WS_Q1) + (size_t)pi * 4096; const bf16* Y0g = (const bf16*)(P.ws + WS_Y0) + (size_t)pi * 4096;
    const bf16* U = (const bf16*)(P.ws + WS_U); bf16* Y = (bf16*)(P.ws + WS_H);
    const int tl = tb * 16 + l15, tg = c * 64 + tl;
    const bf16* qp = Q1g + tl * 64 + quad * 8;
    const bf16x8 q0 = *(const bf16x8*)qp, q1 = *(const bf16x8*)(qp + 32);
    f32x4 y[4];
    u32x2 vc[4], vp[4], gc[4], gp[4];
    const bf16* uc = U + (size_t)tg * NU + h * 64 + quad * 4;
#pragma unroll
    for (int ib = 0; ib < 4; ++ib) {
        const u32x2 y0 = *(const u32x2*)(Y0g + tl * 64 + ib * 16 + quad * 4);
        y[ib] = (f32x4){bf2f(y0.x & 0xffffu), bf2f(y0.x >> 16), bf2f(y0.y & 0xffffu), bf2f(y0.y >> 16)};
        vc[ib] = *(const u32x2*)(uc + C_V + ib * 16); gc[ib] = *(const u32x2*)(uc + C_G + ib * 16);
        vp[ib] = (u32x2){0u, 0u}; gp[ib] = (u32x2){0u, 0u};
        if (tg > 0) { vp[ib] = *(const u32x2*)(uc - NU + C_V + ib * 16); gp[ib] = *(const u32x2*)(uc - NU + C_G + ib * 16); } }
    const float bs = ((const float*)(P.ws + WS_BS))[(size_t)tg * 4 + h];
#pragma unroll
    for (int ib = 0; ib < 4; ++ib) { const bf16* sp = S0g + (ib * 16 + l15) * 64 + quad * 8;
        y[ib] = MFMA16(*(const bf16x8*)sp, q0, y[ib]); y[ib] = MFMA16(*(const bf16x8*)(sp + 32), q1, y[ib]); }
    float s = 0.f;
#pragma unroll
    for (int ib = 0; ib < 4; ++ib) s += (y[ib][0] + y[ib][1]) + (y[ib][2] + y[ib][3]);
    s += __shfl_xor(s, 16); s += __shfl_xor(s, 32);
    const float mean = s * (1.f / 64.f);
    float q = 0.f;
#pragma unroll
    for (int ib = 0; ib < 4; ++ib)
#pragma unroll
        for (int r = 0; r < 4; ++r) { const float d = y[ib][r] - mean; q += d * d; }
    q += __shfl_xor(q, 16); q += __shfl_xor(q, 32);
    const float rstd = rsqrtf(q * (1.f / 64.f) + LNX_EPS);
    const float* mu = PBP(P, PB_MU) + (size_t)l * 1152;
#pragma unroll
    for (int ib = 0; ib < 4; ++ib) { const int chn = h * 64 + ib * 16 + quad * 4, pc = l * 256 + chn;
        float o[4];
#pragma unroll
        for (int r = 0; r < 4; ++r) {
            const unsigned wv = r < 2 ? vc[ib].x : vc[ib].y, wvp = r < 2 ? vp[ib].x : vp[ib].y, wg = r < 2 ? gc[ib].x : gc[ib].y, wgp = r < 2 ? gp[ib].x : gp[ib].y;
            const float cv = bf2f((r & 1) ? (wv >> 16) : (wv & 0xffffu)), pv = bf2f((r & 1) ? (wvp >> 16) : (wvp & 0xffffu));
            const float cg = bf2f((r & 1) ? (wg >> 16) : (wg & 0xffffu)), pg = bf2f((r & 1) ? (wgp >> 16) : (wgp & 0xffffu));
            const float v = cv + (pv - cv) * mu[512 + chn + r], g = cg + (pg - cg) * mu[768 + chn + r];
            const float yn = (y[ib][r] - mean) * rstd * PBP(P, PB_LNW)[pc + r] + PBP(P, PB_LNB)[pc + r];
            o[r] = (yn + bs * v) * silu_f(g); }
        *(u32x2*)(Y + (size_t)tg * D + 512 + chn) = pack4(o[0], o[1], o[2], o[3]); }
}

constexpr int NT = 512;
constexpr int DUP_SUB = -1;
constexpr int REP_XA = 1, REP_S1 = 1, REP_P1 = 1, REP_OUT = 1, REP_SS3 = 1, REP_CMP = 1, REP_Y = 1;
constexpr int LDS_BYTES = 147456, MISC_OFF = LDS_BYTES - 256;
constexpr int CW_BAR = 4096;
static_assert(XA_LDS <= MISC_OFF && S3_LDS <= MISC_OFF && RW_END <= MISC_OFF && CH_END <= MISC_OFF && pg8::STAGE_BYTES <= MISC_OFF, "LDS map");

__global__ void __launch_bounds__(NT, 2) mega_fwd(Params P) {
    extern __shared__ __attribute__((aligned(16))) unsigned char lds_raw[];
    LAS unsigned char* lds_base = (LAS unsigned char*)lds_raw;
    volatile LAS unsigned* MISC = (volatile LAS unsigned*)(lds_base + MISC_OFF);
    const int tid = otid(), wave = __builtin_amdgcn_readfirstlane(tid >> 6), G = gridDim.x, bx = blockIdx.x;
    if (tid < 64) MISC[tid] = 0u;
    __syncthreads();
    XcdBarrier bar = xcd_barrier_post((unsigned*)(P.ws + WS_CTL) + CW_BAR, MISC + 8);
    {
        LAS unsigned char* lds = lds_base; const int gw = bx * 8 + wave, NGW = G * 8;
        stage_blob(P, bx * NT + tid, G * NT);
        for (int it = bx; it < N_PREP_ITEMS; it += G) stage_prep_weights(P, lds, it);
        for (int m = bx; m < MEM_LEN; m += G) stage_memkv(P, lds, m);
        for (int m = gw; m < M; m += NGW) prenorm_row(P.x + (size_t)m * D, P.pre_norm_w, (bf16*)(P.ws + WS_H) + (size_t)m * D, tid & 63);
        xcd_barrier(bar);
    }
    constexpr int PER = 7 + (DUP_SUB >= 0 ? 1 : 0), NPH = 1 + DEPTH * PER;
#pragma unroll 1
    for (int ph = 1; ph < NPH; ++ph) {
        Params Q;
        {   uintptr_t w_ = (uintptr_t)P.ws, o_ = (uintptr_t)P.out, x_ = (uintptr_t)P.x;
            asm volatile("" : "+s"(w_), "+s"(o_), "+s"(x_));
            Q.ws = (unsigned char*)(GAS unsigned char*)w_; Q.out = (float*)(GAS float*)o_; Q.x = (const float*)(GAS const float*)x_; }
        unsigned lds_a = (unsigned)(uintptr_t)lds_base; asm volatile("" : "+s"(lds_a)); LAS unsigned char* lds = (LAS unsigned char*)(uintptr_t)lds_a;
        int bx = blockIdx.x, G = gridDim.x; asm volatile("" : "+s"(bx), "+s"(G));
        const int tid = otid(), wave = __builtin_amdgcn_readfirstlane(tid >> 6), gw = bx * 8 + wave, NGW = G * 8;
        const int l = (ph - 1) / PER, s_ = (ph - 1) % PER, sub = (DUP_SUB >= 0 && s_ > DUP_SUB) ? s_ - 1 : s_;
        if (sub == 0) {
            pg8::Gemm g{(const bf16*)(Q.ws + WS_H), (const bf16*)(Q.ws + WS_WIN) + (size_t)l * NU * D, M, NU, D};
            pg8::StaticOrder S; S.init(M, NU, G, bx);
            pg8::EpiBf16 E{(bf16*)(Q.ws + WS_U), NU};
            pg8::gemm_phase<pg8::EpiBf16, pg8::StaticOrder, true, true>(lds, g, S, E);
        } else if (sub == 1) {
            for (int r_ = 0; r_ < REP_XA; ++r_) for (int it = bx; it < (M / 256) * 4; it += G) stage_xattn(Q, lds, it);
            for (int r_ = 0; r_ < REP_S1; ++r_) for (int it = bx; it < NCHUNK * 2; it += G) stage_ssd_s1(Q, l, lds, it);
            for (int r_ = 0; r_ < REP_P1; ++r_) for (int it = bx; it < NCHUNK * 4; it += G) stage_rwkv_p1(Q, l, lds, it);
        } else if (sub == 2) {
            if (bx < 64) for (int r_ = 0; r_ < REP_CMP; ++r_) stage_rwkv_compose(Q, lds, bx);
            else for (int it = bx - 64; it < 512; it += G - 64) stage_ssd_scan(Q, lds, it);
        } else if (sub == 3) {
            if (bx < 64) for (int r_ = 0; r_ < REP_OUT; ++r_) stage_rwkv_chain(Q, lds, bx);
            else for (int r_ = 0; r_ < REP_SS3; ++r_) for (int it = bx - 64; it < NCHUNK * 2; it += G - 64) stage_ssd_s3(Q, l, lds, it);
        } else if (sub == 4) {
            for (int r_ = 0; r_ < REP_Y; ++r_) for (int wt = gw; wt < NCHUNK * 4 * 4; wt += NGW) stage_rwkv_y(Q, l, wt, tid & 63);
        } else if (sub == 5) {
            pg8::Gemm g{(const bf16*)(Q.ws + WS_H), (const bf16*)(Q.ws + WS_WOUT) + (size_t)l * D * D, M, D, D};
            pg8::StaticOrder S; S.init(M, D, G, bx);
            pg8::EpiF32 E{(float*)(Q.ws + WS_U), D};
            pg8::gemm_phase<pg8::EpiF32, pg8::StaticOrder, true, true>(lds, g, S, E);
        } else {
            const float* xin = l == 0 ? Q.x : Q.out;
            for (int m = gw; m < M; m += NGW)
                post_row((const float*)(Q.ws + WS_U) + (size_t)m * D, xin + (size_t)m * D, PBP(Q, PB_POSTNW) + l * D, Q.out + (size_t)m * D,
                         l + 1 < DEPTH ? PBP(Q, PB_PRENW) + (l + 1) * D : nullptr, l + 1 < DEPTH ? (bf16*)(Q.ws + WS_H) + (size_t)m * D : nullptr, tid & 63);
        }
        if (ph + 1 < NPH) { XcdBarrier b2 = bar; asm volatile("" : "+s"(b2.x), "+s"(b2.bar)); xcd_barrier(b2); }
    }
}

extern "C" void kernel_launch(void* const* d_in, const int* in_sizes, int n_in, void* d_out, int out_size, void* d_ws, size_t ws_size, hipStream_t stream) {
    static int grid = 0;
    if (grid == 0) {
        if (n_in != 24 || in_sizes[0] != M * D || out_size != M * D || ws_size < WS_END) { fprintf(stderr, "kernel_launch: unexpected shapes n_in %d in0 %d out %d ws %zu\n", n_in, n_in > 0 ? in_sizes[0] : -1, out_size, ws_size); grid = -1; return; }
        int dev = 0, cus = 0, per_cu = 0;
        if (hipGetDevice(&dev) != hipSuccess || hipDeviceGetAttribute(&cus, hipDeviceAttributeMultiprocessorCount, dev) != hipSuccess) { grid = -1; return; }
        if (hipFuncSetAttribute((const void*)mega_fwd, hipFuncAttributeMaxDynamicSharedMemorySize, LDS_BYTES) != hipSuccess) { fprintf(stderr, "kernel_launch: hipFuncSetAttribute failed\n"); grid = -1; return; }
        if (hipOccupancyMaxActiveBlocksPerMultiprocessor(&per_cu, (const void*)mega_fwd, NT, LDS_BYTES) != hipSuccess || per_cu < 1) fprintf(stderr, "kernel_launch: occupancy query says %d\n", per_cu);
        (void)hipGetLastError();
        grid = cus;
    }
    if (grid < 0) return;
    if (hipMemsetAsync((char*)d_ws + WS_CTL, 0, 1 * MiB, stream) != hipSuccess) return;
    Params P{};
    const float** pp = (const float**)&P;
    for (int i = 0; i < 24; ++i) pp[i] = (const float*)d_in[i];
    P.out = (float*)d_out; P.ws = (unsigned char*)d_ws;
    hipLaunchKernelGGL(mega_fwd, dim3(grid), dim3(NT), LDS_BYTES, stream, P);
}
```

Measured before the change: 1.863 ms.

## Prefetch SSD conv rows across items, bf16 out-proj output, lighter barriers

Several unrelated changes. The SSD stages s1/s3 now loop internally and prefetch the next item's conv input rows and dt values while computing the current one, with conv weights, bias and norm weights staged in LDS and per-head constants hoisted. The output-projection GEMM epilogue writes bf16 instead of fp32, halving the traffic that post_row reads, at the cost of rounding the pre-norm output. Other edits: __syncthreads is replaced by an LDS-only waitcnt plus s_barrier, the weight transpose uses vectorised loads and stores, a division becomes rcp, and an unroll factor is raised.

```diff
diff --git a/kernel.hip b/kernel.hip
--- a/kernel.hip
+++ b/kernel.hip
@@ -217,6 +217,7 @@
     return *(const LAS bf16x8*)(base + (row0 + (lane & 15)) * ld + k0 + (lane >> 4) * 8);
 }
 #define MFMA16(a, b, c) __builtin_amdgcn_mfma_f32_16x16x32_bf16((a), (b), (c), 0, 0, 0)
+#define BAR_LDS() do { asm volatile("s_waitcnt lgkmcnt(0)" ::: "memory"); __builtin_amdgcn_s_barrier(); asm volatile("" ::: "memory"); } while (0)
 
 #define XB_TMO      128
 #define XB_XCNT(j)  (256  + 64 * (j))
@@ -315,14 +316,18 @@
 }
 template <bool WIN>
 __device__ __forceinline__ void transpose_tile(const float* src, int src_ld, bf16* dst, int K, int n0, int k0, LAS float* scr) {
-    const int tx = otid() & 63, ty = otid() >> 6;
-    const int sc = WIN ? win_src_col(n0 + tx) : (n0 + tx);
-#pragma unroll
-    for (int kk = ty; kk < 64; kk += 8) scr[kk * 65 + tx] = sc >= 0 ? src[(size_t)(k0 + kk) * src_ld + sc] : 0.f;
-    __syncthreads();
-#pragma unroll
-    for (int nn = ty; nn < 64; nn += 8) dst[(size_t)(n0 + nn) * K + k0 + tx] = (bf16)f2bf(scr[tx * 65 + nn]);
-    __syncthreads();
+    const int tid = otid(), kk = tid >> 3, ng = tid & 7;
+    const int sc = WIN ? win_src_col(n0 + ng * 8) : (n0 + ng * 8);
+    f32x4 v0 = (f32x4){0.f, 0.f, 0.f, 0.f}, v1 = v0;
+    { const float* sp = src + (size_t)(k0 + kk) * src_ld + (sc >= 0 ? sc : 0); const f32x4 a0 = *(const f32x4*)sp, a1 = *(const f32x4*)(sp + 4); if (sc >= 0) { v0 = a0; v1 = a1; } }
+    BAR_LDS();
+#pragma unroll
+    for (int j = 0; j < 4; ++j) { scr[(ng * 8 + j) * 65 + kk] = v0[j]; scr[(ng * 8 + 4 + j) * 65 + kk] = v1[j]; }
+    BAR_LDS();
+    const int n = tid >> 3, kg = tid & 7; float o[8];
+#pragma unroll
+    for (int j = 0; j < 8; ++j) o[j] = scr[n * 65 + kg * 8 + j];
+    *(bf16x8*)(dst + (size_t)(n0 + n) * K + k0 + kg * 8) = pack8(o);
 }
 __device__ __forceinline__ void stage_prep_weights(const Params& P, LAS unsigned char* lds, int item) {
     LAS float* scr = (LAS float*)lds;
@@ -361,7 +366,7 @@
     xs[tid] = v0 * rstd * P.mem_norm_w[tid]; xs[512 + tid] = v1 * rstd * P.mem_norm_w[512 + tid];
     __syncthreads();
     float acc = 0.f;
-#pragma unroll 8
+#pragma unroll 32
     for (int k = 0; k < D; ++k) acc += xs[k] * P.w_mem_kv[(size_t)k * 512 + tid];
     {   const int hh = (tid >> 6) & 3, d = tid & 63;
         if (tid < 256) ((bf16*)(P.ws + WS_KV))[(size_t)(hh * 256 + m) * 64 + d] = (bf16)f2bf(acc);
@@ -381,11 +386,12 @@
         const unsigned lo = f2bf(v[j].x * rstd * ww.x) | (f2bf(v[j].y * rstd * ww.y) << 16), hi = f2bf(v[j].z * rstd * ww.z) | (f2bf(v[j].w * rstd * ww.w) << 16);
         o8[64 * j] = (unsigned long long)lo | ((unsigned long long)hi << 32); }
 }
-__device__ __forceinline__ void post_row(const float* orow, const float* xin, const float* pw, float* xout, const float* nw, bf16* hrow, int lane) {
-    const f32x4* orr = (const f32x4*)orow + lane; const f32x4* xr = (const f32x4*)xin + lane; const f32x4* pr = (const f32x4*)pw + lane;
+__device__ __forceinline__ void post_row(const bf16* orow, const float* xin, const float* pw, float* xout, const float* nw, bf16* hrow, int lane) {
+    const f32x4* xr = (const f32x4*)xin + lane; const f32x4* pr = (const f32x4*)pw + lane;
     f32x4 v[4]; float s = 0.f;
 #pragma unroll
-    for (int j = 0; j < 4; ++j) { v[j] = orr[64 * j]; s += (v[j].x * v[j].x + v[j].y * v[j].y) + (v[j].z * v[j].z + v[j].w * v[j].w); }
+    for (int j = 0; j < 4; ++j) { const u32x2 o2 = *((const u32x2*)orow + 64 * j + lane); v[j] = (f32x4){bf2f(o2.x & 0xffffu), bf2f(o2.x >> 16), bf2f(o2.y & 0xffffu), bf2f(o2.y >> 16)};
+        s += (v[j].x * v[j].x + v[j].y * v[j].y) + (v[j].z * v[j].z + v[j].w * v[j].w); }
     const float rstd = rsqrtf(wave_sum(s) * (1.f / D) + NORM_EPS);
     float s2 = 0.f;
 #pragma unroll
@@ -422,7 +428,7 @@
 #pragma unroll
     for (int i = 0; i < 4; ++i) { const int e = tid + i * 512;
         *(LAS u32x4v*)(Ks + (e >> 3) * XA_KLD + (e & 7) * 8) = kp[i]; *(LAS u32x4v*)(VT + (e >> 5) * XA_VLD + (e & 31) * 8) = vp[i]; }
-    __syncthreads();
+    BAR_LDS();
 #pragma unroll
     for (int rb = 0; rb < 2; ++rb) {
         f32x4 acc[16];
@@ -461,47 +467,66 @@
                                                                                    o4[db][2] * inv * silu_f(bf2f(g.y & 0xffffu)), o4[db][3] * inv * silu_f(bf2f(g.y >> 16))); }
         __builtin_amdgcn_sched_barrier(0);
     }
-    __syncthreads();
-}
-
-__device__ __forceinline__ void conv8x8(const bf16* U, int ts, int col, const float* cw, const float* cb, float (&o)[8][8]) {
-    bf16x8 rows[11];
-#pragma unroll
-    for (int i = 0; i < 11; ++i) { const int tt = ts - 3 + i; rows[i] = (bf16x8){0, 0, 0, 0, 0, 0, 0, 0}; if (tt >= 0) rows[i] = *(const bf16x8*)(U + (size_t)tt * NU + col); }
-    float w[4][8], b[8];
-#pragma unroll
-    for (int k = 0; k < 8; ++k) { b[k] = cb[col + k];
-#pragma unroll
-        for (int j = 0; j < 4; ++j) w[j][k] = cw[j * 1024 + col + k]; }
+    BAR_LDS();
+}
+
+__device__ __forceinline__ void conv_issue(const bf16* U, int ts, int col, bf16x8 (&rows)[11]) {
+#pragma unroll
+    for (int i = 0; i < 11; ++i) { const int tt = ts - 3 + i; rows[i] = *(const bf16x8*)(U + (size_t)(tt < 0 ? 0 : tt) * NU + col); }
+}
+__device__ __forceinline__ void conv_weights(const float* cw, const float* cb, int col, LAS float* cwS, int tid) {
+    const int j = tid & 7, cg = tid >> 3;
+    if (j < 5) { const float* src = j < 4 ? cw + j * 1024 + col : cb + col;
+        const f32x4 w0 = *(const f32x4*)src, w1 = *(const f32x4*)(src + 4);
+        *(LAS f32x4*)(cwS + j * 512 + cg * 8) = w0; *(LAS f32x4*)(cwS + j * 512 + cg * 8 + 4) = w1; }
+}
+__device__ __forceinline__ void conv_math(bf16x8 (&rows)[11], int ts, const LAS float* cwS, int cg, float (&o)[8][8]) {
+    if (ts < 3) {
+#pragma unroll
+        for (int i = 0; i < 3; ++i) if (ts - 3 + i < 0) rows[i] = (bf16x8){0, 0, 0, 0, 0, 0, 0, 0}; }
+    float w[5][8];
+#pragma unroll
+    for (int j = 0; j < 5; ++j) { const f32x4 w0 = *(const LAS f32x4*)(cwS + j * 512 + cg * 8), w1 = *(const LAS f32x4*)(cwS + j * 512 + cg * 8 + 4);
+#pragma unroll
+        for (int e = 0; e < 4; ++e) { w[j][e] = w0[e]; w[j][4 + e] = w1[e]; } }
 #pragma unroll
     for (int tok = 0; tok < 8; ++tok)
 #pragma unroll
         for (int k = 0; k < 8; ++k) {
-            const float a = b[k] + w[0][k] * us2f(rows[tok][k]) + w[1][k] * us2f(rows[tok + 1][k]) + w[2][k] * us2f(rows[tok + 2][k]) + w[3][k] * us2f(rows[tok + 3][k]);
+            const float a = w[4][k] + w[0][k] * us2f(rows[tok][k]) + w[1][k] * us2f(rows[tok + 1][k]) + w[2][k] * us2f(rows[tok + 2][k]) + w[3][k] * us2f(rows[tok + 3][k]);
             o[tok][k] = silu_f(a); }
 }
-__device__ __forceinline__ void ssd_dt(const Params& P, int l, int g, float raw, LAS float* dtS, LAS float* acS, int tid) {
-    if (tid < 256) { const int hh = tid >> 6, q = tid & 63, h = g * 4 + hh;
-        const float dt = softplus_f(raw + PBP(P, PB_DTB)[l * 8 + h]);
-        const float A = -__expf(PBP(P, PB_ALOG)[l * 8 + h]);
+__device__ __forceinline__ void ssd_dt(float dtb, float A, float raw, LAS float* dtS, LAS float* acS, int tid) {
+    if (tid < 256) { const int hh = tid >> 6, q = tid & 63;
+        const float dt = softplus_f(raw + dtb);
         float v = dt * A;
 #pragma unroll
         for (int o = 1; o < 64; o <<= 1) { const float t = __shfl_up(v, o); if (q >= o) v += t; }
         dtS[hh * 64 + q] = dt; acS[hh * 64 + q] = v; }
 }
 constexpr int S1_LDS = 2048 + (4 * 64 * 72 + 128 * 72) * 2;
-__device__ __forceinline__ void stage_ssd_s1(const Params& P, int l, LAS unsigned char* lds, int item) {
+__device__ __forceinline__ void stage_ssd_s1(const Params& P, int l, LAS unsigned char* lds, int first, int stride, int end) {
     const int tid = otid(), lane = tid & 63, wave = tid >> 6, quad = lane >> 4, l15 = lane & 15;
-    const int c = item >> 1, g = item & 1, t0 = c * 64;
     LAS float* dtS = (LAS float*)lds; LAS float* acS = dtS + 256; LAS bf16* XT = (LAS bf16*)(lds + 2048); LAS bf16* BT = XT + 4 * 64 * 72;
     const bf16* U = (const bf16*)(P.ws + WS_U);
-    const float raw = tid < 256 ? bf2f(U[(size_t)(t0 + (tid & 63)) * NU + C_DT + g * 4 + (tid >> 6)]) : 0.f;
-    const int tseg = tid & 7, cg = tid >> 3; const bool isx = cg < 32;
-    const int j0 = isx ? cg * 8 : (cg - 32) * 8, col = isx ? C_XS + g * 256 + j0 : C_B + g * 128 + j0;
+    const int tseg = tid & 7, cg = tid < 384 ? tid >> 3 : 0; const bool isx = cg < 32;
+    const int j0 = isx ? cg * 8 : (cg - 32) * 8;
+#define S1_COL(it) (isx ? C_XS + ((it) & 1) * 256 + j0 : C_B + ((it) & 1) * 128 + j0)
+#define S1_RAW(it) (tid < 256 ? bf2f(U[(size_t)(((it) >> 1) * 64 + (tid & 63)) * NU + C_DT + ((it) & 1) * 4 + (tid >> 6)]) : 0.f)
+    bf16x8 rows[11]; float raw = S1_RAW(first);
+    conv_issue(U, (first >> 1) * 64 + tseg * 8, S1_COL(first), rows);
+    LAS float* cwS = (LAS float*)(lds + S1_LDS);
+    if (tid < 384) conv_weights(PBP(P, PB_CONVW) + (size_t)l * 4 * 1024, PBP(P, PB_CONVB) + l * 1024, S1_COL(first), cwS, tid);
+    BAR_LDS();
+    const int hq = l * 8 + (first & 1) * 4 + ((tid >> 6) & 3); const float dtb = PBP(P, PB_DTB)[hq], Aneg = -__expf(PBP(P, PB_ALOG)[hq]);
+    for (int item = first; item < end; item += stride) {
+    const int c = item >> 1, g = item & 1, t0 = c * 64, col = S1_COL(item);
     float o[8][8];
-    if (tid < 384) conv8x8(U, t0 + tseg * 8, col, PBP(P, PB_CONVW) + (size_t)l * 4 * 1024, PBP(P, PB_CONVB) + l * 1024, o);
-    ssd_dt(P, l, g, raw, dtS, acS, tid);
-    __syncthreads();
+    conv_math(rows, t0 + tseg * 8, cwS, cg, o);
+    ssd_dt(dtb, Aneg, raw, dtS, acS, tid);
+    {   const int nx = item + stride < end ? item + stride : item;
+        raw = S1_RAW(nx); conv_issue(U, (nx >> 1) * 64 + tseg * 8, S1_COL(nx), rows); }
+    BAR_LDS();
     if (tid < 384) {
         const int hh = j0 >> 6, p0 = j0 & 63;
         float sc[8];
@@ -514,7 +539,7 @@
             for (int tok = 0; tok < 8; ++tok) v[tok] = o[tok][k] * sc[tok];
             *(LAS bf16x8*)(dst + k * 72) = pack8(v); }
     }
-    __syncthreads();
+    BAR_LDS();
     { const int hh = wave >> 1, nh = wave & 1, h = g * 4 + hh;
         bf16* ST = (bf16*)(P.ws + WS_ST) + ((size_t)(c * 8 + h) * 64) * 128;
 #pragma unroll
@@ -526,7 +551,10 @@
                 *(u32x2*)(ST + (size_t)(pb * 16 + l15) * 128 + nh * 64 + nb * 16 + quad * 4) = pack4(acc[0], acc[1], acc[2], acc[3]); }
         if (tid < 4) ((float*)(P.ws + WS_CD))[c * 8 + g * 4 + tid] = __expf(acS[tid * 64 + 63]);
     }
-    __syncthreads();
+    BAR_LDS();
+    }
+#undef S1_COL
+#undef S1_RAW
 }
 __device__ __forceinline__ void stage_ssd_scan(const Params& P, LAS unsigned char* lds, int blk) {
     const int tid = otid(), pi = tid & 63, seg = tid >> 6;
@@ -537,42 +565,52 @@
     unsigned v[32];
 #pragma unroll
     for (int k = 0; k < 32; ++k) v[k] = *(const unsigned*)(ST + (size_t)(seg * 32 + k) * 65536 + e0);
-    __syncthreads();
+    BAR_LDS();
     float L0 = 0.f, L1 = 0.f, Dt = 1.f;
 #pragma unroll
     for (int k = 0; k < 32; ++k) { const float d = cdS[seg * 32 + k]; L0 = L0 * d + bf2f(v[k] & 0xffffu); L1 = L1 * d + bf2f(v[k] >> 16); Dt *= d; }
     segL[seg * 128 + pi * 2] = L0; segL[seg * 128 + pi * 2 + 1] = L1; if (pi == 0) segD[seg] = Dt;
-    __syncthreads();
+    BAR_LDS();
     float c0 = 0.f, c1 = 0.f;
     for (int s2 = 0; s2 < seg; ++s2) { const float d = segD[s2]; c0 = c0 * d + segL[s2 * 128 + pi * 2]; c1 = c1 * d + segL[s2 * 128 + pi * 2 + 1]; }
 #pragma unroll
     for (int k = 0; k < 32; ++k) { const float d = cdS[seg * 32 + k]; const unsigned o = f2bf(c0) | (f2bf(c1) << 16);
         c0 = c0 * d + bf2f(v[k] & 0xffffu); c1 = c1 * d + bf2f(v[k] >> 16);
         *(unsigned*)(ST + (size_t)(seg * 32 + k) * 65536 + e0) = o; }
-    __syncthreads();
+    BAR_LDS();
 }
 constexpr int S3_LDS = 3072 + (2 * 64 * 136 + 4 * 64 * 72 + 8 * 32 * 72) * 2;
-__device__ __forceinline__ void stage_ssd_s3(const Params& P, int l, LAS unsigned char* lds, int item) {
+__device__ __forceinline__ void stage_ssd_s3(const Params& P, int l, LAS unsigned char* lds, int first, int stride, int end) {
     const int tid = otid(), lane = tid & 63, wave = tid >> 6, quad = lane >> 4, l15 = lane & 15;
-    const int c = item >> 1, g = item & 1, t0 = c * 64;
     LAS float* dtS = (LAS float*)lds; LAS float* acS = dtS + 256; LAS float* red = acS + 256;
     LAS bf16* Cn = (LAS bf16*)(lds + 3072); LAS bf16* Bn = Cn + 64 * 136; LAS bf16* XT = Bn + 64 * 136; LAS bf16* SCw = XT + 4 * 64 * 72 + wave * 32 * 72;
     const bf16* U = (const bf16*)(P.ws + WS_U); bf16* Y = (bf16*)(P.ws + WS_H);
-    const int hh = wave >> 1, qh = wave & 1, h = g * 4 + hh;
-    const float raw = tid < 256 ? bf2f(U[(size_t)(t0 + (tid & 63)) * NU + C_DT + g * 4 + (tid >> 6)]) : 0.f;
+    const int hh = wave >> 1, qh = wave & 1;
+    const int tseg = tid & 7, cg = tid >> 3; const int kind = cg < 32 ? 0 : (cg < 48 ? 1 : 2);
+    const int j0 = kind == 0 ? cg * 8 : (kind == 1 ? (cg - 32) * 8 : (cg - 48) * 8);
+#define S3_COL(it) (kind == 0 ? C_XS + ((it) & 1) * 256 + j0 : (kind == 1 ? C_B + ((it) & 1) * 128 + j0 : C_C + ((it) & 1) * 128 + j0))
+#define S3_RAW(it) (tid < 256 ? bf2f(U[(size_t)(((it) >> 1) * 64 + (tid & 63)) * NU + C_DT + ((it) & 1) * 4 + (tid >> 6)]) : 0.f)
+    bf16x8 rows[11]; float raw = S3_RAW(first);
+    conv_issue(U, (first >> 1) * 64 + tseg * 8, S3_COL(first), rows);
+    LAS float* cwS = (LAS float*)(lds + S3_LDS);
+    conv_weights(PBP(P, PB_CONVW) + (size_t)l * 4 * 1024, PBP(P, PB_CONVB) + l * 1024, S3_COL(first), cwS, tid);
+    LAS float* nwS = cwS + 2560; if (tid < 256) nwS[tid] = PBP(P, PB_SSMNW)[l * 512 + (first & 1) * 256 + tid];
+    BAR_LDS();
+    const int hq = l * 8 + (first & 1) * 4 + ((tid >> 6) & 3); const float dtb = PBP(P, PB_DTB)[hq], Aneg = -__expf(PBP(P, PB_ALOG)[hq]);
+    const float dsk = PBP(P, PB_DSKIP)[l * 8 + (first & 1) * 4 + hh];
+    for (int item = first; item < end; item += stride) {
+    const int c = item >> 1, g = item & 1, t0 = c * 64, h = g * 4 + hh;
     u32x2 zz[2][4];
 #pragma unroll
     for (int qb = 0; qb < 2; ++qb)
 #pragma unroll
         for (int pb = 0; pb < 4; ++pb) zz[qb][pb] = *(const u32x2*)(U + (size_t)(t0 + qh * 32 + qb * 16 + l15) * NU + C_Z + h * 64 + pb * 16 + quad * 4);
-    {
-        const int tseg = tid & 7, cg = tid >> 3; const int kind = cg < 32 ? 0 : (cg < 48 ? 1 : 2);
-        const int j0 = kind == 0 ? cg * 8 : (kind == 1 ? (cg - 32) * 8 : (cg - 48) * 8);
-        const int col = kind == 0 ? C_XS + g * 256 + j0 : (kind == 1 ? C_B + g * 128 + j0 : C_C + g * 128 + j0);
-        float o[8][8];
-        conv8x8(U, t0 + tseg * 8, col, PBP(P, PB_CONVW) + (size_t)l * 4 * 1024, PBP(P, PB_CONVB) + l * 1024, o);
-        ssd_dt(P, l, g, raw, dtS, acS, tid);
-        __syncthreads();
+    {   float o[8][8];
+        conv_math(rows, t0 + tseg * 8, cwS, cg, o);
+        ssd_dt(dtb, Aneg, raw, dtS, acS, tid);
+        {   const int nx = item + stride < end ? item + stride : item;
+            raw = S3_RAW(nx); conv_issue(U, (nx >> 1) * 64 + tseg * 8, S3_COL(nx), rows); }
+        BAR_LDS();
         if (kind == 0) { const int hh2 = j0 >> 6, p0 = j0 & 63;
 #pragma unroll
             for (int k = 0; k < 8; ++k) { float v[8];
@@ -589,7 +627,7 @@
     for (int pb = 0; pb < 4; ++pb)
 #pragma unroll
         for (int ks = 0; ks < 4; ++ks) pf[pb][ks] = *(const bf16x8*)(ST + (size_t)(pb * 16 + l15) * 128 + ks * 32 + quad * 8);
-    __syncthreads();
+    BAR_LDS();
 #pragma unroll
     for (int qb = 0; qb < 2; ++qb)
 #pragma unroll
@@ -611,7 +649,7 @@
             for (int ks = 0; ks < 2; ++ks) yd = MFMA16(ld_frag(XT + hh * 64 * 72, 72, pb * 16, ks * 32, lane), ld_frag(SCw, 72, qb * 16, ks * 32, lane), yd);
 #pragma unroll
             for (int ks = 0; ks < 4; ++ks) yo = MFMA16(pf[pb][ks], ld_frag(Cn, 136, qh * 32 + qb * 16, ks * 32, lane), yo);
-            const int q = qh * 32 + qb * 16 + l15; const float eq = __expf(acS[hh * 64 + q]), idt = 1.f / dtS[hh * 64 + q], dsk = PBP(P, PB_DSKIP)[l * 8 + h];
+            const int q = qh * 32 + qb * 16 + l15; const float eq = __expf(acS[hh * 64 + q]), idt = __builtin_amdgcn_rcpf(dtS[hh * 64 + q]);
             const u32x2 z2 = zz[qb][pb];
 #pragma unroll
             for (int r = 0; r < 4; ++r) { const int p = pb * 16 + quad * 4 + r;
@@ -622,14 +660,17 @@
 #pragma unroll
     for (int qb = 0; qb < 2; ++qb) { float s_ = ssq[qb]; s_ += __shfl_xor(s_, 16); s_ += __shfl_xor(s_, 32);
         if (quad == 0) red[hh * 64 + qh * 32 + qb * 16 + l15] = s_; }
-    __syncthreads();
+    BAR_LDS();
 #pragma unroll
     for (int qb = 0; qb < 2; ++qb) { const int q = qh * 32 + qb * 16 + l15;
         const float tot = red[q] + red[64 + q] + red[128 + q] + red[192 + q]; const float rstd = rsqrtf(tot * (1.f / 256.f) + NORM_EPS);
 #pragma unroll
-        for (int pb = 0; pb < 4; ++pb) { const int p = pb * 16 + quad * 4; const f32x4 nw = *(const f32x4*)(PBP(P, PB_SSMNW) + l * 512 + h * 64 + p);
+        for (int pb = 0; pb < 4; ++pb) { const int p = pb * 16 + quad * 4; const f32x4 nw = *(const LAS f32x4*)(nwS + hh * 64 + p);
             *(u32x2*)(Y + (size_t)(t0 + q) * D + h * 64 + p) = pack4(y[qb][pb][0] * rstd * nw[0], y[qb][pb][1] * rstd * nw[1], y[qb][pb][2] * rstd * nw[2], y[qb][pb][3] * rstd * nw[3]); } }
-    __syncthreads();
+    BAR_LDS();
+    }
+#undef S3_COL
+#undef S3_RAW
 }
 
 constexpr int RW_AT = 0, RW_RT = 9216, RW_KT = 18432, RW_BT = 27648, RW_VT = 36864, RW_KHT = 46080, RW_BHT = 55296, RW_X1T = 64512, RW_X2T = 73728,
@@ -654,13 +695,15 @@
     const float* mu = PBP(P, PB_MU) + (size_t)l * 1152;
     const bf16* ucr = U + (size_t)(t0 + (tid >> 3)) * NU + h * 64 + (tid & 7) * 8;
     const bf16x8 cr = *(const bf16x8*)(ucr + C_R), ck = *(const bf16x8*)(ucr + C_K), cv = *(const bf16x8*)(ucr + C_V);
-    bf16x8 pr = (bf16x8){0, 0, 0, 0, 0, 0, 0, 0}, pk = pr, pv = pr;
-    if (t0 + (tid >> 3) > 0) { pr = *(const bf16x8*)(ucr - NU + C_R); pk = *(const bf16x8*)(ucr - NU + C_K); pv = *(const bf16x8*)(ucr - NU + C_V); }
+    const bool hasp = t0 + (tid >> 3) > 0; const bf16* upr = hasp ? ucr - NU : ucr;
+    bf16x8 pr = *(const bf16x8*)(upr + C_R), pk = *(const bf16x8*)(upr + C_K), pv = *(const bf16x8*)(upr + C_V);
+    if (!hasp) { pr = (bf16x8){0, 0, 0, 0, 0, 0, 0, 0}; pk = pr; pv = pr; }
     {   const int t = tid >> 3, jg = tid & 7, tg = t0 + t;
         const bf16* uc = U + (size_t)tg * NU + C_WL + jg * 8;
         const bf16x8 cw = *(const bf16x8*)uc, ca = *(const bf16x8*)(uc + 64);
-        bf16x8 pw = (bf16x8){0, 0, 0, 0, 0, 0, 0, 0}, pa = pw;
-        if (tg > 0) { pw = *(const bf16x8*)(uc - NU); pa = *(const bf16x8*)(uc - NU + 64); }
+        const bf16* up_ = tg > 0 ? uc - NU : uc;
+        bf16x8 pw = *(const bf16x8*)up_, pa = *(const bf16x8*)(up_ + 64);
+        if (tg == 0) { pw = (bf16x8){0, 0, 0, 0, 0, 0, 0, 0}; pa = pw; }
         float ow[8], oa[8];
 #pragma unroll
         for (int jj = 0; jj < 8; ++jj) { const int j = jg * 8 + jj;
@@ -670,7 +713,7 @@
         const bf16* wt = (const bf16*)(P.ws + WS_W2T) + (size_t)((l * 4 + h) * 64 + t) * 64 + jg * 8;
         *(LAS bf16x8*)(w2T + t * 72 + jg * 8) = *(const bf16x8*)wt; *(LAS bf16x8*)(a2T + t * 72 + jg * 8) = *(const bf16x8*)(wt + 65536);
     }
-    __syncthreads();
+    BAR_LDS();
     {   const int tb = wave & 3; const bool isA = wave >= 4;
         const LAS bf16* Am = isA ? lata : latw; const LAS bf16* Bm = isA ? a2T : w2T; LAS float* Of = isA ? aaF : awF; const int ofs = isA ? 64 : 68;
 #pragma unroll
@@ -680,7 +723,7 @@
 #pragma unroll
             for (int r = 0; r < 4; ++r) Of[(tb * 16 + quad * 4 + r) * ofs + cb * 16 + l15] = acc[r]; }
     }
-    __syncthreads();
+    BAR_LDS();
     {   const int t = tid >> 3, cg = tid & 7, tg = t0 + t, ch0 = cg * 8, gch = h * 64 + ch0;
         float rr[8], k2[8], vv[8], kkn[8], aS[8], lw[8], Lc[8];
         float ss = 0.f, bsum = 0.f;
@@ -712,7 +755,7 @@
         if ((lane >> 3) == 7) {
 #pragma unroll
             for (int jj = 0; jj < 8; ++jj) tot[wave * 64 + ch0 + jj] = Lc[jj]; }
-        __syncthreads();
+        BAR_LDS();
         float oA[8], oR[8], oK[8], oB[8];
 #pragma unroll
         for (int jj = 0; jj < 8; ++jj) { float base = 0.f, LC = 0.f;
@@ -725,7 +768,7 @@
             if (t == 63) wCs[ch0 + jj] = __expf(LC); }
         *(LAS bf16x8*)(At + t * 72 + ch0) = pack8(oA); *(LAS bf16x8*)(Rt + t * 72 + ch0) = pack8(oR); *(LAS bf16x8*)(Kt + t * 72 + ch0) = pack8(oK); *(LAS bf16x8*)(Bt + t * 72 + ch0) = pack8(oB);
     }
-    __syncthreads();
+    BAR_LDS();
     {   const int mat = wave >> 1, half = wave & 1;
         const LAS bf16* Am = mat < 2 ? At : Rt; const LAS bf16* Bm = (mat == 0 || mat == 3) ? Bt : Kt;
         LAS bf16* Ob = mat == 1 ? Mak : (mat == 2 ? Mrk : Mrb);
@@ -741,7 +784,7 @@
                     const bool keep = mat < 2 ? (s_ < t) : (s_ <= t); const float val = keep ? acc[r] : 0.f;
                     if (mat == 0) { Mab[t * 68 + s_] = val; Moff[t * 72 + s_] = (bf16)(sb < tb ? f2bf(val) : 0u); } else Ob[t * 72 + s_] = (bf16)f2bf(val); } }
     }
-    __syncthreads();
+    BAR_LDS();
     if (wave == 0) {
         for (int e = lane; e < 320; e += 64) *(LAS u32x4v*)(Tb + e * 8) = (u32x4v){0u, 0u, 0u, 0u};
         const int b = quad, cc = l15;
@@ -762,7 +805,7 @@
 #pragma unroll
             for (int r = 0; r < 4; ++r) RHS2[(tb * 16 + quad * 4 + r) * 68 + ib * 16 + l15] = acc[r]; }
     }
-    __syncthreads();
+    BAR_LDS();
     {   LAS bf16* XTw = (wave < 4 ? X1T : X2T) + (wave & 3) * 16 * 72; LAS bf16* Rp = (LAS bf16*)(lds + RW_RPT) + wave * 512;
         for (int e = lane; e < 144; e += 64) *(LAS u32x4v*)(XTw + e * 8) = (u32x4v){0u, 0u, 0u, 0u};
         *(LAS u32x4v*)(Rp + lane * 8) = (u32x4v){0u, 0u, 0u, 0u};
@@ -781,7 +824,7 @@
             asm volatile("s_waitcnt lgkmcnt(0)" ::: "memory");
         }
     }
-    __syncthreads();
+    BAR_LDS();
     {   const int mat = wave >> 1, half = wave & 1;
         bf16* Q1g = (bf16*)(P.ws + WS_Q1) + (size_t)pi * 4096; bf16* Y0g = (bf16*)(P.ws + WS_Y0) + (size_t)pi * 4096;
         bf16* PcTg = (bf16*)(P.ws + WS_PCT) + (size_t)pi * 4096; bf16* Gcg = (bf16*)(P.ws + WS_GC) + (size_t)pi * 4096;
@@ -805,7 +848,7 @@
                     *(u32x2*)(PcTg + cl * 64 + r0) = pack4(acc[0] + (r0 == cl ? wc : 0.f), acc[1] + (r0 + 1 == cl ? wc : 0.f), acc[2] + (r0 + 2 == cl ? wc : 0.f), acc[3] + (r0 + 3 == cl ? wc : 0.f)); }
                 else *(u32x2*)(Gcg + ((cb * 64 + lane) * 4 + rb) * 4) = pack4(acc[0], acc[1], acc[2], acc[3]); }
     }
-    __syncthreads();
+    BAR_LDS();
 }
 
 constexpr int CH_PT = 0, CH_SB = 8 * 9216, CH_END = CH_SB + 8 * 2304;
@@ -839,10 +882,10 @@
         for (int s_ = 0; s_ < 8; ++s_) { pt[s_] = *(const u32x4v*)((const bf16*)(P.ws + WS_PCT) + (pi0 + 4 * s_) * 4096 + tid * 8);
             gf[s_][0] = (u32x4v){0u, 0u, 0u, 0u}; gf[s_][1] = gf[s_][0];
             if (kind == 1) { const bf16* gp = (const bf16*)(P.ws + WS_GC) + (pi0 + 4 * s_) * 4096 + (rb * 64 + lane) * 16; gf[s_][0] = *(const u32x4v*)gp; gf[s_][1] = *(const u32x4v*)(gp + 8); } }
-        __syncthreads();
+        BAR_LDS();
 #pragma unroll
         for (int s_ = 0; s_ < 8; ++s_) *(LAS u32x4v*)(PTs + s_ * 4608 + (tid >> 3) * 72 + (tid & 7) * 8) = pt[s_];
-        __syncthreads();
+        BAR_LDS();
 #pragma unroll
         for (int s_ = 0; s_ < 8; ++s_) chain_step(acc, PTs + s_ * 4608, Sb, gf[s_], kind == 1, lane);
     }
@@ -854,7 +897,7 @@
     } else { bf16* Ggg = (bf16*)(P.ws + WS_GG) + (size_t)task * 4096;
 #pragma unroll
         for (int jb = 0; jb < 4; ++jb) *(u32x2*)(Ggg + ((rb * 64 + lane) * 4 + jb) * 4) = pack4(acc[jb][0], acc[jb][1], acc[jb][2], acc[jb][3]); }
-    __syncthreads();
+    BAR_LDS();
 }
 
 __device__ __forceinline__ void stage_rwkv_chain(const Params& P, LAS unsigned char* lds, int task) {
@@ -874,10 +917,10 @@
                 const bf16* ptp = (const bf16*)(P.ws + (grp ? WS_PGT : WS_PCT)) + idx * 4096; const bf16* gp = (const bf16*)(P.ws + (grp ? WS_GG : WS_GC)) + idx * 4096 + (rb * 64 + lane) * 16;
                 pt[s_] = *(const u32x4v*)(ptp + tid * 8);
                 if (wave < 4) { gf[s_][0] = *(const u32x4v*)gp; gf[s_][1] = *(const u32x4v*)(gp + 8); } } }
-        __syncthreads();
+        BAR_LDS();
 #pragma unroll
         for (int s_ = 0; s_ < 8; ++s_) *(LAS u32x4v*)(PTs + s_ * 4608 + (tid >> 3) * 72 + (tid & 7) * 8) = pt[s_];
-        __syncthreads();
+        BAR_LDS();
         if (wave < 4) {
 #pragma unroll
             for (int s_ = 0; s_ < 8; ++s_) { const int sg = s0 + s_;
@@ -894,7 +937,7 @@
                     chain_step(acc, PTs + s_ * 4608, Sb, gf[s_], true, lane); } }
         }
     }
-    __syncthreads();
+    BAR_LDS();
 }
 
 __device__ __forceinline__ void stage_rwkv_y(const Params& P, int l, int wt, int lane) {
@@ -912,8 +955,9 @@
         const u32x2 y0 = *(const u32x2*)(Y0g + tl * 64 + ib * 16 + quad * 4);
         y[ib] = (f32x4){bf2f(y0.x & 0xffffu), bf2f(y0.x >> 16), bf2f(y0.y & 0xffffu), bf2f(y0.y >> 16)};
         vc[ib] = *(const u32x2*)(uc + C_V + ib * 16); gc[ib] = *(const u32x2*)(uc + C_G + ib * 16);
-        vp[ib] = (u32x2){0u, 0u}; gp[ib] = (u32x2){0u, 0u};
-        if (tg > 0) { vp[ib] = *(const u32x2*)(uc - NU + C_V + ib * 16); gp[ib] = *(const u32x2*)(uc - NU + C_G + ib * 16); } }
+        const bf16* up_ = tg > 0 ? uc - NU : uc;
+        vp[ib] = *(const u32x2*)(up_ + C_V + ib * 16); gp[ib] = *(const u32x2*)(up_ + C_G + ib * 16);
+        if (tg == 0) { vp[ib] = (u32x2){0u, 0u}; gp[ib] = (u32x2){0u, 0u}; } }
     const float bs = ((const float*)(P.ws + WS_BS))[(size_t)tg * 4 + h];
 #pragma unroll
     for (int ib = 0; ib < 4; ++ib) { const bf16* sp = S0g + (ib * 16 + l15) * 64 + quad * 8;
@@ -950,7 +994,7 @@
 constexpr int REP_XA = 1, REP_S1 = 1, REP_P1 = 1, REP_OUT = 1, REP_SS3 = 1, REP_CMP = 1, REP_Y = 1;
 constexpr int LDS_BYTES = 147456, MISC_OFF = LDS_BYTES - 256;
 constexpr int CW_BAR = 4096;
-static_assert(XA_LDS <= MISC_OFF && S3_LDS <= MISC_OFF && RW_END <= MISC_OFF && CH_END <= MISC_OFF && pg8::STAGE_BYTES <= MISC_OFF, "LDS map");
+static_assert(XA_LDS <= MISC_OFF && S3_LDS + 11264 <= MISC_OFF && S1_LDS + 10240 <= MISC_OFF && RW_END <= MISC_OFF && CH_END <= MISC_OFF && pg8::STAGE_BYTES <= MISC_OFF, "LDS map");
 
 __global__ void __launch_bounds__(NT, 2) mega_fwd(Params P) {
     extern __shared__ __attribute__((aligned(16))) unsigned char lds_raw[];
@@ -986,25 +1030,25 @@
             pg8::gemm_phase<pg8::EpiBf16, pg8::StaticOrder, true, true>(lds, g, S, E);
         } else if (sub == 1) {
             for (int r_ = 0; r_ < REP_XA; ++r_) for (int it = bx; it < (M / 256) * 4; it += G) stage_xattn(Q, lds, it);
-            for (int r_ = 0; r_ < REP_S1; ++r_) for (int it = bx; it < NCHUNK * 2; it += G) stage_ssd_s1(Q, l, lds, it);
+            for (int r_ = 0; r_ < REP_S1; ++r_) stage_ssd_s1(Q, l, lds, bx, G, NCHUNK * 2);
             for (int r_ = 0; r_ < REP_P1; ++r_) for (int it = bx; it < NCHUNK * 4; it += G) stage_rwkv_p1(Q, l, lds, it);
         } else if (sub == 2) {
             if (bx < 64) for (int r_ = 0; r_ < REP_CMP; ++r_) stage_rwkv_compose(Q, lds, bx);
             else for (int it = bx - 64; it < 512; it += G - 64) stage_ssd_scan(Q, lds, it);
         } else if (sub == 3) {
             if (bx < 64) for (int r_ = 0; r_ < REP_OUT; ++r_) stage_rwkv_chain(Q, lds, bx);
-            else for (int r_ = 0; r_ < REP_SS3; ++r_) for (int it = bx - 64; it < NCHUNK * 2; it += G - 64) stage_ssd_s3(Q, l, lds, it);
+            else for (int r_ = 0; r_ < REP_SS3; ++r_) stage_ssd_s3(Q, l, lds, bx - 64, G - 64, NCHUNK * 2);
         } else if (sub == 4) {
             for (int r_ = 0; r_ < REP_Y; ++r_) for (int wt = gw; wt < NCHUNK * 4 * 4; wt += NGW) stage_rwkv_y(Q, l, wt, tid & 63);
         } else if (sub == 5) {
             pg8::Gemm g{(const bf16*)(Q.ws + WS_H), (const bf16*)(Q.ws + WS_WOUT) + (size_t)l * D * D, M, D, D};
             pg8::StaticOrder S; S.init(M, D, G, bx);
-            pg8::EpiF32 E{(float*)(Q.ws + WS_U), D};
-            pg8::gemm_phase<pg8::EpiF32, pg8::StaticOrder, true, true>(lds, g, S, E);
+            pg8::EpiBf16 E{(bf16*)(Q.ws + WS_U), D};
+            pg8::gemm_phase<pg8::EpiBf16, pg8::StaticOrder, true, true>(lds, g, S, E);
         } else {
             const float* xin = l == 0 ? Q.x : Q.out;
             for (int m = gw; m < M; m += NGW)
-                post_row((const float*)(Q.ws + WS_U) + (size_t)m * D, xin + (size_t)m * D, PBP(Q, PB_POSTNW) + l * D, Q.out + (size_t)m * D,
+                post_row((const bf16*)(Q.ws + WS_U) + (size_t)m * D, xin + (size_t)m * D, PBP(Q, PB_POSTNW) + l * D, Q.out + (size_t)m * D,
                          l + 1 < DEPTH ? PBP(Q, PB_PRENW) + (l + 1) * D : nullptr, l + 1 < DEPTH ? (bf16*)(Q.ws + WS_H) + (size_t)m * D : nullptr, tid & 63);
         }
         if (ph + 1 < NPH) { XcdBarrier b2 = bar; asm volatile("" : "+s"(b2.x), "+s"(b2.bar)); xcd_barrier(b2); }
```

Result: faster. 1.730 ms (-7.2%).
